# Kernel tuning notes

Measured on AMD Instinct MI355X. Metric: run time of the kernel, lower is better.

Reference implementation:

```python
"""One layer of a hybrid diffusion / flow-matching backbone (parallel head groups: FNet-style Fourier mixing + differential attention, then a ConvGLU channel mixer), run for two request groups with shared weights.

Inputs:
  x_prompt (BATCH, SEQ, D_MODEL)            context tokens of new requests (modulated by c_ctx)
  x_sample (DEC_BATCH, DEC_SEQ, D_MODEL)    noisy latent grid tokens (row = t // GRID_W, col = t % GRID_W)
  cache_k  (DEC_BATCH, DEPTH, N_DIFF_HEADS, PAST_LEN, 2, DIFF_HEAD_DIM)  cached QK-normed context keys (k1|k2)
  cache_v  (DEC_BATCH, DEPTH, N_DIFF_HEADS, PAST_LEN, DIFF_V_DIM)       cached context values
  c (DEC_BATCH, D_MODEL) conditioning, c_ctx (D_MODEL,) learned context modulation vector, then weights.
Outputs (tuple):
  y_prompt (BATCH, SEQ, D_MODEL)
  y_sample (DEC_BATCH, DEC_SEQ, D_MODEL)
  new_k    (BATCH, DEPTH, N_DIFF_HEADS, SEQ, 2, DIFF_HEAD_DIM)
  new_v    (BATCH, DEPTH, N_DIFF_HEADS, SEQ, DIFF_V_DIM)
"""
import math
import jax, jax.numpy as jnp
from jax import lax

D_MODEL = 1024
BATCH = 16
SEQ = 256
DEPTH = 1
DEC_BATCH = 8
DEC_SEQ = 1024
PAST_LEN = 512

GRID_W = 64
N_DIFF_HEADS = 6
DIFF_HEAD_DIM = 64
DIFF_V_DIM = 2 * DIFF_HEAD_DIM
N_FOURIER_HEADS = 4
FOURIER_HEAD_DIM = 64
D_FOURIER = N_FOURIER_HEADS * FOURIER_HEAD_DIM
D_ATTN = N_DIFF_HEADS * DIFF_V_DIM
D_MIX = D_FOURIER + D_ATTN
D_QK = N_DIFF_HEADS * 2 * DIFF_HEAD_DIM
D_IN = D_FOURIER + 2 * D_QK + D_ATTN
D_FF = 2816
CONV_W = 3
ROPE_THETA = 10000.0
EPS = 1e-6
Q_BLOCK = 128


def rmsnorm(x, g):
    xf = x.astype(jnp.float32)
    y = xf * lax.rsqrt(jnp.mean(xf * xf, axis=-1, keepdims=True) + EPS)
    return (y * g.astype(jnp.float32)).astype(x.dtype)


def ada_modulation(cond, w_ada, b_ada):
    m = jax.nn.silu(cond) @ w_ada + b_ada
    return jnp.split(m[:, None, :], 6, axis=-1)


def axial_rope_tables(n_tokens):
    rows = n_tokens // GRID_W
    row = jnp.repeat(jnp.arange(rows, dtype=jnp.float32), GRID_W)
    col = jnp.tile(jnp.arange(GRID_W, dtype=jnp.float32), rows)
    n_freq = DIFF_HEAD_DIM // 4
    inv = ROPE_THETA ** (-jnp.arange(n_freq, dtype=jnp.float32) / n_freq)
    ang_r = (row[:, None] * inv)[:, None, :]
    ang_c = (col[:, None] * inv)[:, None, :]
    return (jnp.cos(ang_r), jnp.sin(ang_r), jnp.cos(ang_c), jnp.sin(ang_c))


def rope_half(x, cos, sin):
    x1, x2 = jnp.split(x, 2, axis=-1)
    cos = cos.astype(x.dtype)
    sin = sin.astype(x.dtype)
    return jnp.concatenate([x1 * cos - x2 * sin, x2 * cos + x1 * sin], axis=-1)


def apply_axial_rope(x, cos_r, sin_r, cos_c, sin_c):
    xr, xc = jnp.split(x, 2, axis=-1)
    return jnp.concatenate([rope_half(xr, cos_r, sin_r), rope_half(xc, cos_c, sin_c)], axis=-1)


def fourier_mix(xf):
    B, S, _ = xf.shape
    z = xf.reshape(B, S, N_FOURIER_HEADS, FOURIER_HEAD_DIM).astype(jnp.float32)
    y = jnp.fft.fftn(z, axes=(1, 3), norm='ortho').real
    return y.reshape(B, S, D_FOURIER).astype(xf.dtype)


def diff_attention(q, k, v, lam):
    B, H, Sq = q.shape[:3]
    nb = Sq // Q_BLOCK
    qb = q.reshape(B, H, nb, Q_BLOCK, 2, DIFF_HEAD_DIM).transpose(2, 0, 1, 3, 4, 5)
    scale = DIFF_HEAD_DIM ** -0.5

    def block(qblk):
        s = jnp.einsum('bhqcd,bhkcd->bhcqk', qblk, k).astype(jnp.float32) * scale
        p = jax.nn.softmax(s, axis=-1)
        a = p[:, :, 0] - lam * p[:, :, 1]
        return jnp.einsum('bhqk,bhkd->bhqd', a.astype(v.dtype), v)

    o = lax.map(block, qb)
    return o.transpose(1, 2, 0, 3, 4).reshape(B, H, Sq, DIFF_V_DIM)


def conv_glu(h, w_gate, w_up, conv_w, conv_b, w_down):
    g = h @ w_gate
    gp = jnp.pad(g, ((0, 0), (1, 1), (0, 0)))
    g = gp[:, :-2] * conv_w[0] + gp[:, 1:-1] * conv_w[1] + gp[:, 2:] * conv_w[2] + conv_b
    return (jax.nn.silu(g) * (h @ w_up)) @ w_down


def trunk_layer(x, cond, lp, layer_idx, rope, k_ctx, v_ctx):
    (n1, n2, w_ada, b_ada, w_in, qg, kg, lq1, lk1, lq2, lk2, subg, w_out,
     w_gate, w_up, conv_w, conv_b, w_down) = lp
    B, S, _ = x.shape
    shift1, scale1, gate1, shift2, scale2, gate2 = ada_modulation(cond, w_ada, b_ada)

    h = rmsnorm(x, n1) * (1 + scale1) + shift1
    proj = h @ w_in
    xf, q, k, v = jnp.split(proj, [D_FOURIER, D_FOURIER + D_QK, D_FOURIER + 2 * D_QK], axis=-1)
    q = rmsnorm(q.reshape(B, S, N_DIFF_HEADS, 2, DIFF_HEAD_DIM), qg).transpose(0, 2, 1, 3, 4)
    k = rmsnorm(k.reshape(B, S, N_DIFF_HEADS, 2, DIFF_HEAD_DIM), kg).transpose(0, 2, 1, 3, 4)
    v = v.reshape(B, S, N_DIFF_HEADS, DIFF_V_DIM).transpose(0, 2, 1, 3)
    if rope is not None:
        q = apply_axial_rope(q, *rope)
        k = apply_axial_rope(k, *rope)
    if k_ctx is not None:
        k_all = jnp.concatenate([k, k_ctx.astype(k.dtype)], axis=2)
        v_all = jnp.concatenate([v, v_ctx.astype(v.dtype)], axis=2)
    else:
        k_all, v_all = k, v
    lam_init = 0.8 - 0.6 * math.exp(-0.3 * layer_idx)
    lam = (jnp.exp(jnp.sum(lq1.astype(jnp.float32) * lk1.astype(jnp.float32)))
           - jnp.exp(jnp.sum(lq2.astype(jnp.float32) * lk2.astype(jnp.float32))) + lam_init)
    o = diff_attention(q, k_all, v_all, lam)
    o = rmsnorm(o, subg) * (1.0 - lam_init)
    o = o.transpose(0, 2, 1, 3).reshape(B, S, D_ATTN)
    mix = jnp.concatenate([fourier_mix(xf), o], axis=-1) @ w_out
    x = x + gate1 * mix

    h2 = rmsnorm(x, n2) * (1 + scale2) + shift2
    x = x + gate2 * conv_glu(h2, w_gate, w_up, conv_w, conv_b, w_down)
    return x, k, v


def setup_inputs(seed: int = 0) -> dict:
    key = jax.random.key(seed)
    ks = jax.random.split(key, 26)
    f32 = jnp.float32

    def nrm(k, shape, s):
        return jax.random.normal(k, shape, f32) * s

    return {
        'x_prompt': nrm(ks[0], (BATCH, SEQ, D_MODEL), 1.0),
        'x_sample': nrm(ks[1], (DEC_BATCH, DEC_SEQ, D_MODEL), 1.0),
        'cache_k': nrm(ks[2], (DEC_BATCH, DEPTH, N_DIFF_HEADS, PAST_LEN, 2, DIFF_HEAD_DIM), 1.0),
        'cache_v': nrm(ks[3], (DEC_BATCH, DEPTH, N_DIFF_HEADS, PAST_LEN, DIFF_V_DIM), 1.0),
        'c': nrm(ks[4], (DEC_BATCH, D_MODEL), 1.0),
        'c_ctx': nrm(ks[5], (D_MODEL,), 1.0),
        'norm1_g': 1.0 + nrm(ks[6], (DEPTH, D_MODEL), 0.02),
        'norm2_g': 1.0 + nrm(ks[7], (DEPTH, D_MODEL), 0.02),
        'w_ada': nrm(ks[8], (DEPTH, D_MODEL, 6 * D_MODEL), 0.5 * D_MODEL ** -0.5),
        'b_ada': nrm(ks[9], (DEPTH, 6 * D_MODEL), 0.02),
        'w_in': nrm(ks[10], (DEPTH, D_MODEL, D_IN), D_MODEL ** -0.5),
        'q_norm_g': 1.0 + nrm(ks[11], (DEPTH, DIFF_HEAD_DIM), 0.02),
        'k_norm_g': 1.0 + nrm(ks[12], (DEPTH, DIFF_HEAD_DIM), 0.02),
        'lam_q1': nrm(ks[13], (DEPTH, DIFF_HEAD_DIM), 0.1),
        'lam_k1': nrm(ks[14], (DEPTH, DIFF_HEAD_DIM), 0.1),
        'lam_q2': nrm(ks[15], (DEPTH, DIFF_HEAD_DIM), 0.1),
        'lam_k2': nrm(ks[16], (DEPTH, DIFF_HEAD_DIM), 0.1),
        'subln_g': 1.0 + nrm(ks[17], (DEPTH, DIFF_V_DIM), 0.02),
        'w_out': nrm(ks[18], (DEPTH, D_MIX, D_MODEL), D_MIX ** -0.5),
        'w_gate': nrm(ks[19], (DEPTH, D_MODEL, D_FF), D_MODEL ** -0.5),
        'w_up': nrm(ks[20], (DEPTH, D_MODEL, D_FF), D_MODEL ** -0.5),
        'conv_w': nrm(ks[21], (DEPTH, CONV_W, D_FF), CONV_W ** -0.5),
        'conv_b': nrm(ks[22], (DEPTH, D_FF), 0.02),
        'w_down': nrm(ks[23], (DEPTH, D_FF, D_MODEL), D_FF ** -0.5),
    }


def reference(x_prompt, x_sample, cache_k, cache_v, c, c_ctx,
              norm1_g, norm2_g, w_ada, b_ada, w_in, q_norm_g, k_norm_g,
              lam_q1, lam_k1, lam_q2, lam_k2, subln_g, w_out,
              w_gate, w_up, conv_w, conv_b, w_down):
    rope = axial_rope_tables(x_sample.shape[1])
    y_p = x_prompt
    y_s = x_sample
    k_list, v_list = [], []
    for i in range(DEPTH):
        lp = (norm1_g[i], norm2_g[i], w_ada[i], b_ada[i], w_in[i], q_norm_g[i], k_norm_g[i],
              lam_q1[i], lam_k1[i], lam_q2[i], lam_k2[i], subln_g[i], w_out[i],
              w_gate[i], w_up[i], conv_w[i], conv_b[i], w_down[i])
        y_p, k_i, v_i = trunk_layer(y_p, c_ctx[None, :], lp, i, None, None, None)
        k_list.append(k_i)
        v_list.append(v_i)
        y_s, _, _ = trunk_layer(y_s, c, lp, i, rope, cache_k[:, i], cache_v[:, i])
    new_k = jnp.stack(k_list, axis=1)
    new_v = jnp.stack(v_list, axis=1)
    return (y_p, y_s, new_k, new_v)
```

## Files before the change

kernel.hip:

```cpp
#include <hip/hip_runtime.h>
#include <cstdio>
#include <cstdint>

#ifndef MK_N_LAUNCHES
#define MK_N_LAUNCHES 1
#endif
#define LAS __attribute__((address_space(3)))
#define GAS __attribute__((address_space(1)))
typedef unsigned short bf16_t;
typedef short bf16x8 __attribute__((ext_vector_type(8)));
typedef short s16x4 __attribute__((ext_vector_type(4)));
typedef float f32x2 __attribute__((ext_vector_type(2)));
typedef float f32x4 __attribute__((ext_vector_type(4)));
typedef float f32x16 __attribute__((ext_vector_type(16)));
typedef unsigned u32x2 __attribute__((ext_vector_type(2)));
typedef unsigned u32x4 __attribute__((ext_vector_type(4)));
typedef __bf16 bf16x2_t __attribute__((ext_vector_type(2)));
typedef GAS unsigned gu32;
#define RLX_AGENT __ATOMIC_RELAXED, __HIP_MEMORY_SCOPE_AGENT
#define LDS_WAIT() asm volatile("s_waitcnt lgkmcnt(0)" ::: "memory")
#define VM_WAIT() asm volatile("s_waitcnt vmcnt(0)" ::: "memory")
__device__ __forceinline__ unsigned pk2(float lo, float hi) { f32x2 v = {lo, hi}; bf16x2_t b = __builtin_convertvector(v, bf16x2_t); return __builtin_bit_cast(unsigned, b); }
__device__ __forceinline__ bf16_t f2bf(float x) { return (bf16_t)(pk2(x, 0.f) & 0xffffu); }
__device__ __forceinline__ float wave_sum(float v) {
#pragma unroll
    for (int o = 1; o < 64; o <<= 1) v += __shfl_xor(v, o);
    return v;
}
__device__ __forceinline__ float wave_max(float v) {
#pragma unroll
    for (int o = 1; o < 64; o <<= 1) v = fmaxf(v, __shfl_xor(v, o));
    return v;
}

constexpr int DM = 1024, NTOK = 12288, NTOK_P = 4096, NH = 6;
constexpr int SP = 256, SS = 1024, SKS = 1536, PAST = 512;
constexpr int DIN = 2560, DFF = 2816, KOUT = 1280, NGU = 5632, NADA = 6144;
constexpr float EPS = 1e-6f;
constexpr float C2 = 0.125f * 1.4426950408889634f;
constexpr float ONE_M_LAMINIT = 0.8f, LAM_INIT = 0.2f;

constexpr size_t MiB = 1u << 20;
constexpr size_t WS_CTL = 0, CTL_ZERO_BYTES = 1 * MiB;
constexpr size_t WS_ADA = 1 * MiB;
constexpr size_t WS_BIAS2 = 1 * MiB + 256 * 1024;
constexpr size_t WS_ROPE = 1 * MiB + 512 * 1024;
constexpr size_t WS_SSQ = 2 * MiB;
constexpr size_t WS_WIN = 3 * MiB;
constexpr size_t WS_WOUT = 8 * MiB;
constexpr size_t WS_WGU = 11 * MiB;
constexpr size_t WS_WDN = 22 * MiB;
constexpr size_t WS_DFTS = 28 * MiB;
constexpr size_t WS_DFTP = 32 * MiB;
constexpr size_t WS_H = 33 * MiB;
constexpr size_t WS_XFT_P = 58 * MiB, WS_XFT_S = 60 * MiB;
constexpr size_t WS_Q_P = 64 * MiB, WS_Q_S = 70 * MiB;
constexpr size_t WS_K_P = 82 * MiB, WS_K_S = 88 * MiB;
constexpr size_t WS_V_P = 106 * MiB, WS_V_S = 112 * MiB;
constexpr size_t WS_MIX = 130 * MiB;
constexpr size_t WS_G = 58 * MiB, WS_U = 124 * MiB;
constexpr size_t WS_END = 190 * MiB;
constexpr int CW_TMO = 0, CW_CODE = 1, CW_KMAX = 64, CW_BAR = 4096;

constexpr int RING_OFF = 0, RING_BYTES = 131072;
constexpr int ATT_WSC_OFF = RING_BYTES;
constexpr int LDSCTL_OFF = RING_BYTES + 2048, MISC_OFF = LDSCTL_OFF + 320;
constexpr int LDS_BYTES = 147456;
constexpr int NWAVES = 8;
namespace pg8 {
#define PG8_LAS __attribute__((address_space(3)))
typedef unsigned short bf16_t;
typedef short bf16x8 __attribute__((ext_vector_type(8)));
typedef float f32x4 __attribute__((ext_vector_type(4)));
typedef unsigned u32x4 __attribute__((ext_vector_type(4)));
constexpr int BM = 256, BK = 64, HALF = 128, HTB = HALF * BK * 2  , STAGE_BYTES = 8 * HTB, NXCD = 8, WGM = 8;

__host__ __device__ __forceinline__ int lds_byte(int r, int c) { const int st = (r >> 4) * 2 + (c >> 5), rr = r & 15, cc = c & 31, ob = rr * 64 + cc * 2; return st * 1024 + (ob ^ (((ob >> 9) & 1) << 5)); }
__host__ __device__ __forceinline__ void stage_rc(int b, int& R, int& C) { const int st = b / 1024, sb = b % 1024, swz = sb ^ (((sb >> 9) & 1) << 5); R = (st >> 1) * 16 + swz / 64; C = (st & 1) * 32 + (swz % 64) / 2; }
__host__ __device__ __forceinline__ int perm32(int rho) { const int n = rho >> 4, i = rho & 15; return 8 * (i >> 2) + 4 * n + (i & 3); }

struct Unit { int pm, pn; };
struct Gemm { const bf16_t* A; const bf16_t* Bt; int M, N, K; };

struct StaticOrder {
    int nM, nN, nwg, G, c;
    __host__ __device__ void init(int M, int N, int G_, int c_) { nM = M / BM; nN = N / BM; nwg = nM * nN; G = G_; c = c_; }
    __host__ __device__ bool next(int i, Unit& u) const {
        const long L = (long)i * G + c; if (L >= nwg) return false;
        int wgid = (int)L; { const int q = nwg / NXCD, r = nwg % NXCD, xcd = wgid % NXCD, off = wgid / NXCD; wgid = (xcd < r ? xcd * (q + 1) : r * (q + 1) + (xcd - r) * q) + off; }
        const int nig = WGM * nN, gid = wgid / nig, fm = gid * WGM, gsz = (nM - fm) < WGM ? (nM - fm) : WGM;
        u.pm = fm + ((wgid % nig) % gsz); u.pn = (wgid % nig) / gsz; return true;
    }
    __device__ __forceinline__ void a_ready(const Unit&) const {}
    __device__ __forceinline__ void done(const Unit&) const {}
};

__device__ __forceinline__ unsigned cvt_pk_bf16(float lo, float hi) { unsigned r; asm volatile("v_cvt_pk_bf16_f32 %0, %1, %2" : "=v"(r) : "v"(lo), "v"(hi)); return r; }
template <class Epi, class Sched, bool ALIGN_EPI = false, bool SP2 = false>
__device__ __forceinline__ void gemm_phase(PG8_LAS unsigned char* lds, const Gemm g, const Sched& S, const Epi& E) {
    const int tid = threadIdx.x, wid = __builtin_amdgcn_readfirstlane(tid >> 6), lane = tid & 63, wr = wid >> 2, wc = wid & 3, fr = lane & 15, fq = lane >> 4;
    const int K = g.K, nt = K / BK;
    unsigned voffA[2], voffB[2];
#pragma unroll
    for (int i = 0; i < 2; ++i) { int R, C; stage_rc(tid * 16 + i * 8192, R, C); const int Rb = Epi::PERM ? ((R & ~31) + perm32(R & 31)) : R;
        voffA[i] = (unsigned)(R * K + C) * 2u; voffB[i] = (unsigned)(Rb * K + C) * 2u; }
    const size_t kstep = (size_t)(BK * 2);
    const size_t hstep = (size_t)HALF * K * 2;
    const size_t tstep = 2 * hstep;
    const unsigned ldsw = (unsigned)wid * 1024u;
    const int aoff = lds_byte(wr * 64 + fr, fq * 8), boff = lds_byte(wc * 32 + fr, fq * 8);
#define PG8_SA(b, h) (((b) * 2 + (h)) * HTB)
#define PG8_SB(b, h) ((4 + (b) * 2 + (h)) * HTB)
#define PG8_STAGE(bufoff, gbase, voff) do { _Pragma("unroll") for (int _i = 0; _i < 2; ++_i) \
        __builtin_amdgcn_global_load_lds((const unsigned*)((const char*)(gbase) + (voff)[_i]), (PG8_LAS unsigned*)(lds + (bufoff) + ldsw + _i * 8192), 16, 0, 0); } while (0)
#define PG8_LDA(dst, b, h) do { _Pragma("unroll") for (int m = 0; m < 4; ++m) _Pragma("unroll") for (int k = 0; k < 2; ++k) dst[m][k] = *(const PG8_LAS bf16x8*)(lds + PG8_SA(b, h) + aoff + m * 2048 + k * 1024); } while (0)
#define PG8_LDB(dst, b, h) do { _Pragma("unroll") for (int n = 0; n < 2; ++n) _Pragma("unroll") for (int k = 0; k < 2; ++k) dst[n][k] = *(const PG8_LAS bf16x8*)(lds + PG8_SB(b, h) + boff + n * 2048 + k * 1024); } while (0)
#define PG8_MMA(ai, bj, At, Bt) do { __builtin_amdgcn_s_setprio(1); _Pragma("unroll") for (int m = 0; m < 4; ++m) _Pragma("unroll") for (int n = 0; n < 2; ++n) _Pragma("unroll") for (int k = 0; k < 2; ++k) \
        acc[ai][bj][m][n] = __builtin_amdgcn_mfma_f32_16x16x32_bf16(Bt[n][k], At[m][k], acc[ai][bj][m][n], 0, 0, 0); __builtin_amdgcn_s_setprio(0); } while (0)
#define PG8_WAIT_V(n) asm volatile("s_waitcnt vmcnt(" #n ")" ::: "memory")
#define PG8_WAIT_L(n) asm volatile("s_waitcnt lgkmcnt(" #n ")" ::: "memory")
#define PG8_BAR __builtin_amdgcn_s_barrier()
#define PG8_SCHED __builtin_amdgcn_sched_barrier(0)
    Unit cur, nxt; int ui = 0;
    if (!S.next(0, cur)) return;
    f32x4 acc[2][2][4][2];
#pragma unroll
    for (int a = 0; a < 2; ++a)
#pragma unroll
        for (int b = 0; b < 2; ++b)
#pragma unroll
            for (int m = 0; m < 4; ++m)
#pragma unroll
                for (int n = 0; n < 2; ++n) acc[a][b][m][n] = (f32x4){0.f, 0.f, 0.f, 0.f};
    bf16x8 At[4][2], B0[2][2], B1[2][2];
    const char* cA = (const char*)g.A + (size_t)cur.pm * tstep; const char* cB = (const char*)g.Bt + (size_t)cur.pn * tstep;
    S.a_ready(cur);
    if constexpr (SP2) {
        PG8_STAGE(PG8_SB(0, 0), cB, voffB); PG8_STAGE(PG8_SB(0, 1), cB + hstep, voffB); PG8_STAGE(PG8_SA(0, 0), cA, voffA); PG8_STAGE(PG8_SA(0, 1), cA + hstep, voffA);
        if (wr == 1) PG8_BAR;
        PG8_WAIT_V(2); PG8_BAR;
        PG8_STAGE(PG8_SB(1, 0), cB + kstep, voffB); PG8_STAGE(PG8_SA(1, 0), cA + kstep, voffA); PG8_STAGE(PG8_SB(1, 1), cB + hstep + kstep, voffB);
        PG8_WAIT_V(6); PG8_BAR;
    } else {
        PG8_STAGE(PG8_SB(0, 0), cB, voffB); PG8_STAGE(PG8_SA(0, 0), cA, voffA); PG8_STAGE(PG8_SB(0, 1), cB + hstep, voffB); PG8_STAGE(PG8_SA(0, 1), cA + hstep, voffA);
        if (wr == 1) PG8_BAR;
        PG8_WAIT_V(4); PG8_BAR;
        PG8_STAGE(PG8_SB(1, 0), cB + kstep, voffB); PG8_STAGE(PG8_SA(1, 0), cA + kstep, voffA); PG8_STAGE(PG8_SB(1, 1), cB + hstep + kstep, voffB);
        PG8_WAIT_V(6); PG8_BAR;
    }
    for (;;) {
        const bool has_next = S.next(ui + 1, nxt);
        const char* nA = has_next ? (const char*)g.A + (size_t)nxt.pm * tstep : cA; const char* nB = has_next ? (const char*)g.Bt + (size_t)nxt.pn * tstep : cB;
        for (int t = 0; t < nt; t += 2) {
            const bool last = (t == nt - 2);
            const char* a1 = cA + (size_t)(t + 1) * kstep;
            const char* a2 = last ? nA : cA + (size_t)(t + 2) * kstep; const char* b2 = last ? nB : cB + (size_t)(t + 2) * kstep;
            const char* a3 = a2 + kstep; const char* b3 = b2 + kstep;
            if (last && has_next) S.a_ready(nxt);
            if constexpr (SP2) {
            PG8_LDB(B0, 0, 0); PG8_LDB(B1, 0, 1); PG8_SCHED; PG8_LDA(At, 0, 0); PG8_STAGE(PG8_SA(1, 1), a1 + hstep, voffA);
            PG8_WAIT_V(8); PG8_WAIT_L(0); PG8_BAR; PG8_MMA(0, 0, At, B0); PG8_MMA(0, 1, At, B1); PG8_BAR; PG8_SCHED;
            PG8_LDA(At, 0, 1); PG8_STAGE(PG8_SB(0, 0), b2, voffB); PG8_STAGE(PG8_SB(0, 1), b2 + hstep, voffB); PG8_STAGE(PG8_SA(0, 0), a2, voffA);
            PG8_WAIT_V(8); PG8_WAIT_L(0); PG8_BAR; PG8_MMA(1, 0, At, B0); PG8_MMA(1, 1, At, B1); PG8_BAR; PG8_SCHED;
            PG8_LDB(B0, 1, 0); PG8_LDB(B1, 1, 1); PG8_SCHED; PG8_LDA(At, 1, 0); PG8_STAGE(PG8_SA(0, 1), a2 + hstep, voffA);
            PG8_WAIT_V(8); PG8_WAIT_L(0); PG8_BAR; PG8_MMA(0, 0, At, B0); PG8_MMA(0, 1, At, B1); PG8_BAR; PG8_SCHED;
            PG8_LDA(At, 1, 1); PG8_STAGE(PG8_SB(1, 0), b3, voffB); PG8_STAGE(PG8_SB(1, 1), b3 + hstep, voffB); PG8_STAGE(PG8_SA(1, 0), a3, voffA);
            PG8_WAIT_V(8); PG8_WAIT_L(0); PG8_BAR; PG8_MMA(1, 0, At, B0); PG8_MMA(1, 1, At, B1); PG8_BAR; PG8_SCHED;
            } else {
            PG8_LDB(B0, 0, 0); PG8_SCHED; PG8_LDA(At, 0, 0); PG8_STAGE(PG8_SA(1, 1), a1 + hstep, voffA);
            PG8_WAIT_L(8); PG8_BAR; PG8_WAIT_L(0); PG8_MMA(0, 0, At, B0); PG8_BAR; PG8_SCHED;
            PG8_LDB(B1, 0, 1); PG8_STAGE(PG8_SB(0, 0), b2, voffB);
            PG8_BAR; PG8_WAIT_L(0); PG8_MMA(0, 1, At, B1); PG8_BAR;
            PG8_LDA(At, 0, 1); PG8_STAGE(PG8_SA(0, 0), a2, voffA);
            PG8_BAR; PG8_WAIT_L(0); PG8_MMA(1, 0, At, B0); PG8_BAR; PG8_SCHED;
            PG8_STAGE(PG8_SB(0, 1), b2 + hstep, voffB);
            PG8_WAIT_V(6); PG8_BAR; PG8_MMA(1, 1, At, B1); PG8_BAR;
            PG8_LDB(B0, 1, 0); PG8_SCHED; PG8_LDA(At, 1, 0); PG8_STAGE(PG8_SA(0, 1), a2 + hstep, voffA);
            PG8_WAIT_L(8); PG8_BAR; PG8_WAIT_L(0); PG8_MMA(0, 0, At, B0); PG8_BAR; PG8_SCHED;
            PG8_LDB(B1, 1, 1); PG8_STAGE(PG8_SB(1, 0), b3, voffB);
            PG8_BAR; PG8_WAIT_L(0); PG8_MMA(0, 1, At, B1); PG8_BAR;
            PG8_LDA(At, 1, 1); PG8_STAGE(PG8_SA(1, 0), a3, voffA);
            PG8_BAR; PG8_WAIT_L(0); PG8_MMA(1, 0, At, B0); PG8_BAR; PG8_SCHED;
            PG8_STAGE(PG8_SB(1, 1), b3 + hstep, voffB);
            PG8_WAIT_V(6); PG8_BAR; PG8_MMA(1, 1, At, B1); PG8_BAR;
            }
        }
        if constexpr (ALIGN_EPI) { if (wr == 0) PG8_BAR; }
        if constexpr (!Epi::AFTER_DRAIN) { E(acc, cur, wr, wc, fr, fq); S.done(cur); }
        if (!has_next) break;
#pragma unroll
        for (int a = 0; a < 2; ++a)
#pragma unroll
            for (int b = 0; b < 2; ++b)
#pragma unroll
                for (int m = 0; m < 4; ++m)
#pragma unroll
                    for (int n = 0; n < 2; ++n) acc[a][b][m][n] = (f32x4){0.f, 0.f, 0.f, 0.f};
        cur = nxt; cA = nA; cB = nB; ++ui;
        if constexpr (ALIGN_EPI) { if (wr == 1) PG8_BAR; }
    }
    PG8_WAIT_V(0);
    if constexpr (!ALIGN_EPI) { if (wr == 0) PG8_BAR; }
    PG8_BAR;
    if constexpr (Epi::AFTER_DRAIN) { E.fused(acc, cur, wr, wc, fr, fq, lds, wid, lane); S.done(cur); }
#undef PG8_SA
#undef PG8_SB
#undef PG8_STAGE
#undef PG8_LDA
#undef PG8_LDB
#undef PG8_MMA
#undef PG8_WAIT_V
#undef PG8_WAIT_L
#undef PG8_BAR
#undef PG8_SCHED
}
}
#define XB_TMO      128
#define XB_XCNT(j)  (256  + 64 * (j))
#define XB_XSUB(j)  (1280 + 64 * (j))
#define XB_XGEN(j)  (2304 + 64 * (j))
#define XB_TOP      3328
#define XB_TOPGEN   3392
#define XCD_BAR_WORDS 3456
#define XB_SPIN_CAP (1u << 18)

__device__ __forceinline__ unsigned xb_ld(unsigned* p)              { return __hip_atomic_load(p, __ATOMIC_RELAXED, __HIP_MEMORY_SCOPE_AGENT); }
__device__ __forceinline__ unsigned xb_add(unsigned* p, unsigned v) { return __hip_atomic_fetch_add(p, v, __ATOMIC_RELAXED, __HIP_MEMORY_SCOPE_AGENT); }
__device__ __forceinline__ unsigned xb_xcc_id() { return (unsigned)__builtin_amdgcn_s_getreg((3 << 11) | 20) & 0xFu; }
#define XB_SPIN(cond, bar) do { unsigned _sp = 0; while (cond) { __builtin_amdgcn_s_sleep(1); \
    if ((++_sp & 255u) == 0u) { if (xb_ld(&(bar)[XB_TMO])) break; if (_sp > XB_SPIN_CAP) { atomicAdd(&(bar)[XB_TMO], 1u); break; } } } } while (0)

struct XcdBarrier {
    unsigned* bar; unsigned x;
    volatile LAS unsigned* st;
};

__device__ __forceinline__ XcdBarrier xcd_barrier_post(unsigned* bar, volatile LAS unsigned* st) {
    XcdBarrier b; b.bar = bar; b.x = xb_xcc_id(); b.st = st;
    if (threadIdx.x == 0) (void)xb_add(&bar[XB_XCNT(b.x)], 1u);
    return b;
}
__device__ __forceinline__ void xcd_barrier_complete(unsigned* bar, unsigned x, unsigned& nloc, unsigned& nx) {
    const unsigned G = gridDim.x * gridDim.y * gridDim.z;
    unsigned sum, cnt, mine, sp = 0u;
    for (;;) {
        sum = 0u; cnt = 0u; mine = 0u;
#pragma unroll
        for (unsigned j = 0; j < 16; ++j) { const unsigned c = xb_ld(&bar[XB_XCNT(j)]); sum += c; cnt += (c > 0u) ? 1u : 0u; mine = (j == x) ? c : mine; }
        if (sum == G) break;
        __builtin_amdgcn_s_sleep(1);
        if ((++sp & 255u) == 0u) { if (xb_ld(&bar[XB_TMO])) break; if (sp > XB_SPIN_CAP) { atomicAdd(&bar[XB_TMO], 1u); break; } }
    }
    nloc = mine > 0u ? mine : 1u; nx = cnt > 0u ? cnt : 1u;
}

__device__ __forceinline__ void xcd_barrier(const XcdBarrier& b) {
    asm volatile("s_waitcnt vmcnt(0)" ::: "memory");
    __syncthreads();
    if (threadIdx.x == 0) {
        unsigned* bar = b.bar;
        __builtin_amdgcn_s_waitcnt(0);
        unsigned nloc = b.st[0], nx = b.st[1];
        if (nloc == 0u) { xcd_barrier_complete(bar, b.x, nloc, nx); b.st[0] = nloc; b.st[1] = nx; }
        const unsigned old = xb_add(&bar[XB_XSUB(b.x)], 1u);
        const unsigned gen = old / nloc;
        if (old + 1u == (gen + 1u) * nloc) {
            __builtin_amdgcn_fence(__ATOMIC_RELEASE, "agent");
            asm volatile("s_waitcnt vmcnt(0)" ::: "memory");
            const unsigned og = xb_add(&bar[XB_TOP], 1u);
            const unsigned tg = og / nx;
            if (og + 1u == (tg + 1u) * nx) xb_add(&bar[XB_TOPGEN], 1u);
            else XB_SPIN(xb_ld(&bar[XB_TOPGEN]) == tg, bar);
            __builtin_amdgcn_fence(__ATOMIC_ACQUIRE, "agent");
            xb_add(&bar[XB_XGEN(b.x)], 1u);
            asm volatile("s_waitcnt vmcnt(0)" ::: "memory");
        } else {
            XB_SPIN(xb_ld(&bar[XB_XGEN(b.x)]) == gen, bar);
            __builtin_amdgcn_fence(__ATOMIC_ACQUIRE, "agent");
            asm volatile("s_waitcnt vmcnt(0)" ::: "memory");
        }
    }
    __syncthreads();
}
namespace attn {
constexpr int V_OFF = 0, K_OFF = 32768, EX_OFF = 65536;
#define ATT_KSWZ(row, colB) ((row) * 128 + ((colB) ^ ((((row) >> 1) & 7) << 4)))
#define ATT_SBAR() __builtin_amdgcn_sched_barrier(0)
__device__ __forceinline__ int crow(int r, int hi) { return (r & 3) + 8 * (r >> 2) + 4 * hi; }
__device__ __forceinline__ int v_st(int k, int c) { const int kk = (k & ~0xC) | ((k & 4) << 1) | ((k & 8) >> 1); return ((kk >> 3) * 4 + (c >> 5)) * 512 + ((kk & 7) * 32 + (c & 31)) * 2; }
__device__ __forceinline__ int v_rd_base(int lane) { return ((lane & 3) << 3) | (((lane >> 2) & 3) << 6) | (((lane >> 4) & 1) << 5) | (((lane >> 5) & 1) << 8); }
constexpr int v_rd_off(int d0, int ks, int half) { return d0 * 512 + ks * 4096 + half * 2048; }
template <int OFF> __device__ __forceinline__ s16x4 tr_read(int vb) {
    s16x4 r; asm volatile("ds_read_b64_tr_b16 %0, %1 offset:%2" : "=&v"(r) : "v"(vb), "i"(OFF) : "memory"); return r;
}
template <int D0> __device__ __forceinline__ void pv_one(f32x16& od, int vb, bf16x8 pa0, bf16x8 pa1, bf16x8 pa2, bf16x8 pa3) {
    const s16x4 l0 = tr_read<v_rd_off(D0, 0, 0)>(vb), h0 = tr_read<v_rd_off(D0, 0, 1)>(vb), l1 = tr_read<v_rd_off(D0, 1, 0)>(vb), h1 = tr_read<v_rd_off(D0, 1, 1)>(vb);
    const s16x4 l2 = tr_read<v_rd_off(D0, 2, 0)>(vb), h2 = tr_read<v_rd_off(D0, 2, 1)>(vb), l3 = tr_read<v_rd_off(D0, 3, 0)>(vb), h3 = tr_read<v_rd_off(D0, 3, 1)>(vb);
    asm volatile("s_waitcnt lgkmcnt(0)" ::: "memory"); ATT_SBAR();
#define ATT_PK(L, H) (bf16x8){L[0], L[1], L[2], L[3], H[0], H[1], H[2], H[3]}
    od = __builtin_amdgcn_mfma_f32_32x32x16_bf16(pa0, ATT_PK(l0, h0), od, 0, 0, 0);
    od = __builtin_amdgcn_mfma_f32_32x32x16_bf16(pa1, ATT_PK(l1, h1), od, 0, 0, 0);
    od = __builtin_amdgcn_mfma_f32_32x32x16_bf16(pa2, ATT_PK(l2, h2), od, 0, 0, 0);
    od = __builtin_amdgcn_mfma_f32_32x32x16_bf16(pa3, ATT_PK(l3, h3), od, 0, 0, 0);
#undef ATT_PK
}
__device__ __forceinline__ void pv_all(f32x16* o, int vb, bf16x8 pa0, bf16x8 pa1, bf16x8 pa2, bf16x8 pa3) {
    pv_one<0>(o[0], vb, pa0, pa1, pa2, pa3); pv_one<1>(o[1], vb, pa0, pa1, pa2, pa3); pv_one<2>(o[2], vb, pa0, pa1, pa2, pa3); pv_one<3>(o[3], vb, pa0, pa1, pa2, pa3);
}
__device__ __forceinline__ void qkt(f32x16& p0, f32x16& p1, const LAS unsigned char* Kt, const bf16x8* qr, float negref, int r32, int hi) {
#pragma unroll
    for (int r = 0; r < 16; ++r) { p0[r] = negref; p1[r] = negref; }
#pragma unroll
    for (int d0 = 0; d0 < 4; ++d0) { const int cb = (d0 * 16 + hi * 8) * 2;
        const bf16x8 b0 = *(const LAS bf16x8*)(Kt + ATT_KSWZ(r32, cb));
        const bf16x8 b1 = *(const LAS bf16x8*)(Kt + ATT_KSWZ(32 + r32, cb));
        p0 = __builtin_amdgcn_mfma_f32_32x32x16_bf16(b0, qr[d0], p0, 0, 0, 0);
        p1 = __builtin_amdgcn_mfma_f32_32x32x16_bf16(b1, qr[d0], p1, 0, 0, 0); }
}
__device__ __forceinline__ void exp_half(f32x16& p) {
#pragma unroll
    for (int r = 0; r < 16; ++r) p[r] = __builtin_amdgcn_exp2f(p[r]);
}
__device__ __forceinline__ void finish_sm(f32x16& p0, f32x16& p1, float& l_reg, bf16x8& pa0, bf16x8& pa1, bf16x8& pa2, bf16x8& pa3) {
    exp_half(p1);
    float ps = 0.f;
#pragma unroll
    for (int r = 0; r < 16; ++r) ps += p0[r];
#pragma unroll
    for (int r = 0; r < 16; ++r) ps += p1[r];
    l_reg += ps;
#define ATT_PK4(P, BASE, OUT) do { unsigned a0 = pk2(P[BASE + 0], P[BASE + 1]), a1 = pk2(P[BASE + 2], P[BASE + 3]);   \
    unsigned b0 = pk2(P[BASE + 4], P[BASE + 5]), b1 = pk2(P[BASE + 6], P[BASE + 7]);                              \
    auto r0 = __builtin_amdgcn_permlane32_swap(a0, b0, false, false); auto r1 = __builtin_amdgcn_permlane32_swap(a1, b1, false, false); \
    u32x4 w = {r0[0], r1[0], r0[1], r1[1]}; OUT = __builtin_bit_cast(bf16x8, w); } while (0)
    ATT_PK4(p0, 0, pa0); ATT_PK4(p0, 8, pa1); ATT_PK4(p1, 0, pa2); ATT_PK4(p1, 8, pa3);
#undef ATT_PK4
}

__device__ __forceinline__ void attn_unit(LAS unsigned char* lds, const bf16_t* __restrict__ Qh, const bf16_t* __restrict__ Kh, const bf16_t* __restrict__ Vh,
                                          int Sq, int Sk, int q0, bf16_t* __restrict__ outp, float lam, float negref, const float* __restrict__ subg) {
    const int tid = threadIdx.x, wid = __builtin_amdgcn_readfirstlane(tid >> 6), lane = tid & 63, r32 = lane & 31, hi = lane >> 5;
    const int comp = wid >> 2, qs = wid & 3;
    LAS unsigned char* V_lds = lds + V_OFF; LAS unsigned char* K_lds = lds + K_OFF;
    LAS float* wsf = (LAS float*)(lds + ATT_WSC_OFF) + wid * 64;
    bf16x8 qr[4];
    { const bf16_t* Qw = Qh + ((size_t)comp * Sq + q0 + qs * 32 + r32) * 64 + hi * 8;
#pragma unroll
      for (int d0 = 0; d0 < 4; ++d0) qr[d0] = *(const bf16x8*)(Qw + d0 * 16); }
    const int krow = tid >> 3, kcb = (tid & 7) * 16, kst = ATT_KSWZ(krow, kcb);
    const int sr = tid >> 4, sc = (tid & 15) * 8, vst0 = v_st(sr, sc), vst1 = v_st(32 + sr, sc);
    const bf16_t* Kg0 = Kh + tid * 8; const bf16_t* Kg1 = Kh + (size_t)Sk * 64 + tid * 8;
    const bf16_t* Vg0 = Vh + (size_t)sr * 128 + sc; const bf16_t* Vg1 = Vh + (size_t)(32 + sr) * 128 + sc;
    const int vb0 = (int)(unsigned)(uintptr_t)V_lds + v_rd_base(lane);
    const LAS unsigned char* Kc = K_lds + comp * 8192;
    bf16x8 sE_k0, sE_k1, sE_v0, sE_v1;
#define ATT_SLOAD(S, j) do { S##_k0 = *(const bf16x8*)(Kg0 + (size_t)(j) * 4096); S##_k1 = *(const bf16x8*)(Kg1 + (size_t)(j) * 4096); \
    S##_v0 = *(const bf16x8*)(Vg0 + (size_t)(j) * 8192); S##_v1 = *(const bf16x8*)(Vg1 + (size_t)(j) * 8192); } while (0)
#define ATT_SWRITE(b, S) do { *(LAS bf16x8*)(V_lds + (b) * 16384 + vst0) = S##_v0; *(LAS bf16x8*)(V_lds + (b) * 16384 + vst1) = S##_v1; \
    *(LAS bf16x8*)(K_lds + (b) * 16384 + kst) = S##_k0; *(LAS bf16x8*)(K_lds + (b) * 16384 + 8192 + kst) = S##_k1; } while (0)
#define ATT_SWAIT() asm volatile("s_waitcnt vmcnt(0)" ::: "memory")
    float l_reg = 0.f; f32x16 o[4];
#pragma unroll
    for (int d = 0; d < 4; ++d)
#pragma unroll
        for (int r = 0; r < 16; ++r) o[d][r] = 0.f;
    f32x16 pA0, pA1, pB0, pB1; bf16x8 pa0, pa1, pa2, pa3; const int NT = Sk / 64;
    ATT_SLOAD(sE, 0); asm volatile("s_waitcnt vmcnt(0)" ::: "memory"); ATT_SWRITE(0, sE); __syncthreads();
    qkt(pA0, pA1, Kc, qr, negref, r32, hi); exp_half(pA0);
    ATT_SLOAD(sE, 1);
    ATT_SWAIT(); ATT_SWRITE(1, sE); __syncthreads();
    for (int j = 1; j + 1 < NT; j += 2) {
        ATT_SBAR(); qkt(pB0, pB1, Kc + 16384, qr, negref, r32, hi);
        finish_sm(pA0, pA1, l_reg, pa0, pa1, pa2, pa3); ATT_SBAR();
        ATT_SLOAD(sE, j + 1); ATT_SBAR();
        pv_all(o, vb0, pa0, pa1, pa2, pa3); exp_half(pB0);
        __syncthreads(); ATT_SWAIT(); ATT_SWRITE(0, sE);
        __syncthreads();
        ATT_SBAR(); qkt(pA0, pA1, Kc, qr, negref, r32, hi);
        finish_sm(pB0, pB1, l_reg, pa0, pa1, pa2, pa3); ATT_SBAR();
        ATT_SLOAD(sE, j + 2); ATT_SBAR();
        pv_all(o, vb0 + 16384, pa0, pa1, pa2, pa3); exp_half(pA0);
        __syncthreads(); ATT_SWAIT(); ATT_SWRITE(1, sE);
        __syncthreads();
    }
    ATT_SBAR(); qkt(pB0, pB1, Kc + 16384, qr, negref, r32, hi);
    finish_sm(pA0, pA1, l_reg, pa0, pa1, pa2, pa3); ATT_SBAR();
    pv_all(o, vb0, pa0, pa1, pa2, pa3); exp_half(pB0);
    finish_sm(pB0, pB1, l_reg, pa0, pa1, pa2, pa3); ATT_SBAR();
    pv_all(o, vb0 + 16384, pa0, pa1, pa2, pa3);
#undef ATT_SLOAD
#undef ATT_SWRITE
#undef ATT_SWAIT
    { auto rr = __builtin_amdgcn_permlane32_swap(__float_as_uint(l_reg), __float_as_uint(l_reg), false, false); l_reg = __uint_as_float(rr[0]) + __uint_as_float(rr[1]); }
    int lz = lane; asm volatile("" : "+v"(lz));
    const int r32e = lz & 31, hie = lz >> 5;
    if (hie == 0) wsf[r32e] = l_reg;
    LDS_WAIT();
    float rli[16];
#pragma unroll
    for (int r = 0; r < 16; ++r) rli[r] = 1.0f / wsf[(r & 3) + 8 * (r >> 2) + 4 * hie];
    LAS float* ex = (LAS float*)(lds + EX_OFF) + qs * 4096;
    LAS float* exl = ex + lz;
    if (comp == 1) {
#pragma unroll
        for (int d0 = 0; d0 < 4; ++d0)
#pragma unroll
            for (int r = 0; r < 16; ++r) exl[(d0 * 16 + r) * 64] = o[d0][r] * rli[r];
    }
    __syncthreads();
    if (comp == 0) {
#pragma unroll
        for (int d0 = 0; d0 < 4; ++d0)
#pragma unroll
            for (int r = 0; r < 16; ++r) o[d0][r] = o[d0][r] * rli[r] - lam * exl[(d0 * 16 + r) * 64];
        LDS_WAIT(); asm volatile("" ::: "memory");
        LAS float* wb[4];
#pragma unroll
        for (int q = 0; q < 4; ++q) { const int rq = q + 4 * hie; wb[q] = ex + rq * 128 + (r32e ^ (rq << 2)); }
#pragma unroll
        for (int d0 = 0; d0 < 4; ++d0)
#pragma unroll
            for (int r = 0; r < 16; ++r) wb[r & 3][(r >> 2) * 1024 + d0 * 32] = o[d0][r];
        LDS_WAIT(); asm volatile("" ::: "memory");
        const int row2 = lz >> 1, half = lz & 1, x3 = (row2 & 7) << 2;
        const LAS float* rb = ex + row2 * 128 + 64 * half;
        f32x4 v[16]; float ss = 0.f;
#pragma unroll
        for (int i = 0; i < 16; ++i) { v[i] = *(const LAS f32x4*)(rb + ((4 * i) ^ x3)); ss += (v[i][0] * v[i][0] + v[i][1] * v[i][1]) + (v[i][2] * v[i][2] + v[i][3] * v[i][3]); }
        ss += __shfl_xor(ss, 1);
        const float rinv = rsqrtf(ss * (1.0f / 128.0f) + EPS) * ONE_M_LAMINIT;
        bf16_t* orow = outp + (size_t)(q0 + qs * 32 + row2) * KOUT + 64 * half;
        const float* sg = subg + 64 * half;
#pragma unroll
        for (int i = 0; i < 8; ++i) { const f32x4 g0 = *(const f32x4*)(sg + 8 * i), g1 = *(const f32x4*)(sg + 8 * i + 4); const f32x4 a = v[2 * i] * rinv * g0, b = v[2 * i + 1] * rinv * g1;
            u32x4 w; w.x = pk2(a[0], a[1]); w.y = pk2(a[2], a[3]); w.z = pk2(b[0], b[1]); w.w = pk2(b[2], b[3]); *(u32x4*)(orow + 8 * i) = w; }
    }
}
#undef ATT_KSWZ
#undef ATT_SBAR
}
struct Params {
    const float *x_p, *x_s, *cache_k, *cache_v, *c, *c_ctx, *n1, *n2, *w_ada, *b_ada, *w_in, *qg, *kg, *lq1, *lk1, *lq2, *lk2, *subg, *w_out, *w_gate, *w_up, *conv_w, *conv_b, *w_down;
    float* out; unsigned char* ws; int ph_lo, ph_hi, li, pad;
};
__device__ __forceinline__ int invperm32(int c) { return 16 * ((c >> 2) & 1) + 4 * (c >> 3) + (c & 3); }
__device__ __forceinline__ int rowperm(int n) { return (n & ~31) | invperm32(n & 31); }
__device__ __forceinline__ const float* xrow_ptr(const Params& P, int m) { return m < NTOK_P ? P.x_p + (size_t)m * DM : P.x_s + (size_t)(m - NTOK_P) * DM; }
__device__ __forceinline__ int modrow_of_tile(int pm) { return pm < 16 ? 0 : 1 + ((pm - 16) >> 2); }

template <int NC> __device__ __forceinline__ void gemv9_slab(const LAS float* vec, LAS float* red, const float* __restrict__ W, int ldw, int c0, const float* __restrict__ bias, float* __restrict__ out, int ldo, int oc0, int tid) {
    constexpr int NCG = NC / 4, KPAR = 512 / NCG, KP = KPAR + 1;
    const int cg = tid % NCG, ks = tid / NCG;
    float a[9][4];
#pragma unroll
    for (int j = 0; j < 9; ++j)
#pragma unroll
        for (int e = 0; e < 4; ++e) a[j][e] = 0.f;
    if (ks < KPAR) {
#pragma unroll 4
        for (int k = ks; k < 1024; k += KPAR) {
            const f32x4 w = *(const f32x4*)(W + (size_t)k * ldw + c0 + 4 * cg);
#pragma unroll
            for (int j = 0; j < 9; ++j) { const float v = vec[j * 1024 + k]; a[j][0] += v * w[0]; a[j][1] += v * w[1]; a[j][2] += v * w[2]; a[j][3] += v * w[3]; }
        }
#pragma unroll
        for (int j = 0; j < 9; ++j)
#pragma unroll
            for (int e = 0; e < 4; ++e) red[(j * NC + cg * 4 + e) * KP + ks] = a[j][e];
    }
    __syncthreads();
    if (tid < 9 * NC) { float s = 0.f; for (int q = 0; q < KPAR; ++q) s += red[tid * KP + q]; const int j = tid / NC, c = tid % NC; out[(size_t)j * ldo + oc0 + c] = s + (bias ? bias[oc0 + c] : 0.f); }
    __syncthreads();
}
template <class DestRow>
__device__ __forceinline__ void transpose_item(const float* __restrict__ W, int ldw, int k0, int n0, bf16_t* __restrict__ WT, int ldt, int kd0, DestRow dest, LAS float* scr, int lane) {
#pragma unroll 8
    for (int i = 0; i < 32; ++i) { const int kk = 2 * i + (lane >> 5); scr[kk * 33 + (lane & 31)] = W[(size_t)(k0 + kk) * ldw + n0 + (lane & 31)]; }
    LDS_WAIT(); asm volatile("" ::: "memory");
    const int c = lane & 7;
#pragma unroll
    for (int j = 0; j < 4; ++j) { const int n = (lane >> 3) + 8 * j; const LAS float* s = scr + (8 * c) * 33 + n;
        u32x4 o; o.x = pk2(s[0 * 33], s[1 * 33]); o.y = pk2(s[2 * 33], s[3 * 33]); o.z = pk2(s[4 * 33], s[5 * 33]); o.w = pk2(s[6 * 33], s[7 * 33]);
        *(u32x4*)(WT + (size_t)dest(n0 + n) * ldt + kd0 + 8 * c) = o; }
    LDS_WAIT(); asm volatile("" ::: "memory");
}
struct DestIn { __device__ __forceinline__ int operator()(int n) const { const int tile = n >> 8, tc = n & 255; int p;
    if (tile == 0) p = tc; else if (tile <= 6) p = 128 * ((tc >> 5) & 1) + 32 * (tc >> 6) + (tc & 31); else p = rowperm(tc); return tile * 256 + p; } };
struct DestPerm { __device__ __forceinline__ int operator()(int n) const { return rowperm(n); } };
struct DestGU { int up; __device__ __forceinline__ int operator()(int f) const { return (f >> 7) * 256 + up * 128 + rowperm(f & 127); } };
__device__ __forceinline__ void fout_item(const float* __restrict__ w_out, bf16_t* __restrict__ WT, int h, int nb, LAS float* scr, int lane) {
#pragma unroll
    for (int i = 0; i < 16; ++i) { const int d = 4 * i + (lane >> 4), j = lane & 15; scr[d * 17 + j] = w_out[(size_t)(64 * h + d) * DM + 16 * nb + j]; }
    LAS float* ctab = scr + 1088; LAS float* stab = scr + 1152;
    ctab[lane] = __builtin_amdgcn_cosf((float)lane * (1.0f / 64.0f)); stab[lane] = __builtin_amdgcn_sinf((float)lane * (1.0f / 64.0f));
    LDS_WAIT(); asm volatile("" ::: "memory");
    float ac[16], as_[16];
#pragma unroll
    for (int j = 0; j < 16; ++j) { ac[j] = 0.f; as_[j] = 0.f; }
#pragma unroll 2
    for (int d = 0; d < 64; ++d) { const int idx = (d * lane) & 63; const float cv = ctab[idx], sv = stab[idx];
#pragma unroll
        for (int j = 0; j < 16; ++j) { const float w = scr[d * 17 + j]; ac[j] += cv * w; as_[j] += sv * w; } }
#pragma unroll
    for (int j = 0; j < 16; ++j) { const int row = rowperm(16 * nb + j);
        WT[(size_t)row * KOUT + 64 * h + lane] = f2bf(ac[j] * 0.125f); WT[(size_t)row * KOUT + 256 + 64 * h + lane] = f2bf(-as_[j] * 0.125f); }
    LDS_WAIT(); asm volatile("" ::: "memory");
}

constexpr int I_TIN = 16 * 80, I_TOUT = 12 * 32, I_TG = 16 * 88, I_TU = 16 * 88, I_TDN = 44 * 32, I_FOUT = 4 * 64, I_CK = 3072, I_CV = 3072, I_DFTS = 4096, I_DFTP = 256, I_ROPE = 1;
constexpr int P0_ITEMS = I_TIN + I_TOUT + I_TG + I_TU + I_TDN + I_FOUT + I_CK + I_CV + I_DFTS + I_DFTP + I_ROPE;
__device__ __forceinline__ void p0_prep(const Params& P, LAS unsigned char* lds, int tid, int lane, int wave, int vcu, int G) {
    unsigned char* ws = P.ws;
    LAS float* vec = (LAS float*)lds; LAS float* red = (LAS float*)(lds + 36864);
    for (int i = tid; i < 9 * 1024; i += 512) { const int j = i >> 10, k = i & 1023; const float x = (j == 0) ? P.c_ctx[k] : P.c[(j - 1) * 1024 + k]; vec[i] = x / (1.0f + expf(-x)); }
    __syncthreads();
    for (int s = blockIdx.x; s < NADA / 24; s += G) gemv9_slab<24>(vec, red, P.w_ada, NADA, 24 * s, P.b_ada, (float*)(ws + WS_ADA), NADA, 24 * s, tid);
    __syncthreads();
    LAS float* scr = (LAS float*)(lds + wave * 9216);
    bf16_t* Wt_in = (bf16_t*)(ws + WS_WIN); bf16_t* Wt_out = (bf16_t*)(ws + WS_WOUT); bf16_t* Wt_gu = (bf16_t*)(ws + WS_WGU); bf16_t* Wt_dn = (bf16_t*)(ws + WS_WDN);
    const int gw = vcu * NWAVES + wave, NGW = G * NWAVES;
    for (int it = gw; it < P0_ITEMS; it += NGW) {
        int r = it;
        if (r < I_TIN) { transpose_item(P.w_in, DIN, 64 * (r / 80), 32 * (r % 80), Wt_in, DM, 64 * (r / 80), DestIn{}, scr, lane); continue; } r -= I_TIN;
        if (r < I_TOUT) { const int kb = r >> 5, nb = r & 31; transpose_item(P.w_out, DM, 256 + 64 * kb, 32 * nb, Wt_out, KOUT, 512 + 64 * kb, DestPerm{}, scr, lane); continue; } r -= I_TOUT;
        if (r < I_TG) { transpose_item(P.w_gate, DFF, 64 * (r / 88), 32 * (r % 88), Wt_gu, DM, 64 * (r / 88), DestGU{0}, scr, lane); continue; } r -= I_TG;
        if (r < I_TU) { transpose_item(P.w_up, DFF, 64 * (r / 88), 32 * (r % 88), Wt_gu, DM, 64 * (r / 88), DestGU{1}, scr, lane); continue; } r -= I_TU;
        if (r < I_TDN) { const int kb = r >> 5, nb = r & 31; transpose_item(P.w_down, DM, 64 * kb, 32 * nb, Wt_dn, DFF, 64 * kb, DestPerm{}, scr, lane); continue; } r -= I_TDN;
        if (r < I_FOUT) { fout_item(P.w_out, Wt_out, r >> 6, r & 63, scr, lane); continue; } r -= I_FOUT;
        if (r < I_CK) {
            bf16_t* Ks = (bf16_t*)(ws + WS_K_S); float mx = 0.f;
#pragma unroll
            for (int j = 0; j < 4; ++j) { const int q4 = r * 256 + j * 64 + lane, e = q4 * 4; const f32x4 x = *(const f32x4*)(P.cache_k + e);
                const int d = e & 63, cc = (e >> 6) & 1, p = (e >> 7) & 511, bh = e >> 16;
                u32x2 w; w.x = pk2(x[0], x[1]); w.y = pk2(x[2], x[3]); *(u32x2*)(Ks + ((size_t)(bh * 2 + cc) * SKS + 1024 + p) * 64 + d) = w;
                float ss = (x[0] * x[0] + x[1] * x[1]) + (x[2] * x[2] + x[3] * x[3]);
                ss += __shfl_xor(ss, 1); ss += __shfl_xor(ss, 2); ss += __shfl_xor(ss, 4); ss += __shfl_xor(ss, 8); mx = fmaxf(mx, ss); }
            mx = wave_max(mx);
            if (lane == 0) atomicMax((unsigned*)(ws + WS_CTL) + CW_KMAX, __float_as_uint(mx));
            continue; } r -= I_CK;
        if (r < I_CV) {
            bf16_t* Vs = (bf16_t*)(ws + WS_V_S);
#pragma unroll
            for (int j = 0; j < 4; ++j) { const int q4 = r * 256 + j * 64 + lane, e = q4 * 4; const f32x4 x = *(const f32x4*)(P.cache_v + e);
                const int dv = e & 127, p = (e >> 7) & 511, bh = e >> 16;
                u32x2 w; w.x = pk2(x[0], x[1]); w.y = pk2(x[2], x[3]); *(u32x2*)(Vs + ((size_t)bh * SKS + 1024 + p) * 128 + dv) = w; }
            continue; } r -= I_CV;
        if (r < I_DFTS + I_DFTP) {
            const bool smp = r < I_DFTS; const int lg = smp ? 10 : 8, S = 1 << lg; const int item = smp ? r : r - I_DFTS; bf16_t* Dm = (bf16_t*)(ws + (smp ? WS_DFTS : WS_DFTP));
            const float sc = smp ? 0.03125f : 0.0625f, invS = 1.0f / (float)S; const int idx0 = item * 512 + lane * 8, f = idx0 >> lg, s0 = idx0 & (S - 1), kf = f & (S - 1); const bool isSin = f >= S;
            float v[8];
#pragma unroll
            for (int i = 0; i < 8; ++i) { const float fr = (float)((kf * (s0 + i)) & (S - 1)) * invS; v[i] = (isSin ? __builtin_amdgcn_sinf(fr) : __builtin_amdgcn_cosf(fr)) * sc; }
            u32x4 w; w.x = pk2(v[0], v[1]); w.y = pk2(v[2], v[3]); w.z = pk2(v[4], v[5]); w.w = pk2(v[6], v[7]); *(u32x4*)(Dm + idx0) = w;
            continue; } r -= I_DFTS + I_DFTP;
        {
            f32x2* T = (f32x2*)(ws + WS_ROPE);
#pragma unroll
            for (int j = 0; j < 16; ++j) { const int ent = j * 64 + lane, pos = ent >> 4, i = ent & 15; const float inv = powf(10000.0f, -(float)i * (1.0f / 16.0f)); const float ang = (float)pos * inv, rev = ang * 0.15915494309189535f;
                T[ent] = (f32x2){__builtin_amdgcn_cosf(rev), __builtin_amdgcn_sinf(rev)}; }
        }
    }
}

__device__ __forceinline__ void p1_norm(const Params& P, LAS unsigned char* lds, int tid, int lane, int wave, int vcu, int G) {
    unsigned char* ws = P.ws; const float* ada = (const float*)(ws + WS_ADA);
    LAS float* vec = (LAS float*)lds; LAS float* red = (LAS float*)(lds + 36864);
    for (int i = tid; i < 9 * 1024; i += 512) { const int j = i >> 10, k = i & 1023; vec[i] = ada[(size_t)j * NADA + 3072 + k]; }
    __syncthreads();
    for (int s = blockIdx.x; s < 352; s += G) { const int mat = s / 176, c0 = (s % 176) * 16;
        gemv9_slab<16>(vec, red, mat ? P.w_up : P.w_gate, DFF, c0, nullptr, (float*)(ws + WS_BIAS2), NGU, mat * DFF + c0, tid); }
    bf16_t* Hb = (bf16_t*)(ws + WS_H);
    const int gw = vcu * NWAVES + wave, NGW = G * NWAVES;
    for (int m = gw; m < NTOK; m += NGW) {
        const int mr = m < NTOK_P ? 0 : 1 + ((m - NTOK_P) >> 10);
        const f32x4* xr = (const f32x4*)xrow_ptr(P, m) + lane;
        f32x4 v[4]; float s = 0.f;
#pragma unroll
        for (int j = 0; j < 4; ++j) { v[j] = xr[64 * j]; s += (v[j][0] * v[j][0] + v[j][1] * v[j][1]) + (v[j][2] * v[j][2] + v[j][3] * v[j][3]); }
        const float rstd = rsqrtf(wave_sum(s) * (1.0f / DM) + EPS);
        const f32x4* g1 = (const f32x4*)P.n1 + lane; const f32x4* sh = (const f32x4*)(ada + (size_t)mr * NADA) + lane; const f32x4* scl = (const f32x4*)(ada + (size_t)mr * NADA + 1024) + lane;
        u32x2* o8 = (u32x2*)(Hb + (size_t)m * DM) + lane;
#pragma unroll
        for (int j = 0; j < 4; ++j) { const f32x4 hv = v[j] * rstd * g1[64 * j] * (scl[64 * j] + 1.0f) + sh[64 * j]; u32x2 w; w.x = pk2(hv[0], hv[1]); w.y = pk2(hv[2], hv[3]); o8[64 * j] = w; }
    }
}

using pg8::Unit;
struct EpiInProj {
    static constexpr bool PERM = false, AFTER_DRAIN = false;
    unsigned char* ws; float* newk; float* newv; const float* qg; const float* kg;
    __device__ __forceinline__ void operator()(const f32x4 (&acc)[2][2][4][2], const Unit& u, int wr, int wc, int fr_, int fq_) const {
        int fr = fr_, fq = fq_; asm volatile("" : "+v"(fr), "+v"(fq));
        const bool prompt = u.pm < 16; const int b = prompt ? u.pm : (u.pm - 16) >> 2; const int s0 = prompt ? 0 : ((u.pm - 16) & 3) * 256; const int S = prompt ? SP : SS, Sk = prompt ? SP : SKS;
        if (u.pn == 0) {
            bf16_t* base = (bf16_t*)(ws + (prompt ? WS_XFT_P : WS_XFT_S)) + (size_t)b * 256 * S;
#pragma unroll
            for (int ai = 0; ai < 2; ++ai)
#pragma unroll
                for (int m = 0; m < 4; ++m) { const int s = s0 + 128 * ai + 64 * wr + 16 * m + fr;
#pragma unroll
                    for (int bj = 0; bj < 2; ++bj)
#pragma unroll
                        for (int n = 0; n < 2; ++n)
#pragma unroll
                            for (int e = 0; e < 4; ++e) { const int ch = 128 * bj + 32 * wc + 16 * n + 4 * fq + e; base[(size_t)ch * S + s] = f2bf(acc[ai][bj][m][n][e]); } }
        } else if (u.pn <= 6) {
            const bool isq = u.pn <= 3; const int t = isq ? u.pn - 1 : u.pn - 4; const int head = 2 * t + (wc >> 1), comp = wc & 1;
            const float* gsrc = isq ? qg : kg; f32x4 g[2][2];
#pragma unroll
            for (int bj = 0; bj < 2; ++bj)
#pragma unroll
                for (int n = 0; n < 2; ++n) g[bj][n] = *(const f32x4*)(gsrc + 32 * bj + 16 * n + 4 * fq);
            bf16_t* dst = isq ? (bf16_t*)(ws + (prompt ? WS_Q_P : WS_Q_S)) + ((size_t)((b * NH + head) * 2 + comp) * S) * 64
                              : (bf16_t*)(ws + (prompt ? WS_K_P : WS_K_S)) + ((size_t)((b * NH + head) * 2 + comp) * Sk) * 64;
            const f32x2* rope = (const f32x2*)(ws + WS_ROPE);
#pragma unroll
            for (int ai = 0; ai < 2; ++ai)
#pragma unroll
                for (int m = 0; m < 4; ++m) { const int s = s0 + 128 * ai + 64 * wr + 16 * m + fr;
                    f32x4 v[2][2]; float ss = 0.f;
#pragma unroll
                    for (int bj = 0; bj < 2; ++bj)
#pragma unroll
                        for (int n = 0; n < 2; ++n) { v[bj][n] = acc[ai][bj][m][n]; ss += (v[bj][n][0] * v[bj][n][0] + v[bj][n][1] * v[bj][n][1]) + (v[bj][n][2] * v[bj][n][2] + v[bj][n][3] * v[bj][n][3]); }
                    ss += __shfl_xor(ss, 16); ss += __shfl_xor(ss, 32);
                    const float rinv = rsqrtf(ss * (1.0f / 64.0f) + EPS);
#pragma unroll
                    for (int bj = 0; bj < 2; ++bj)
#pragma unroll
                        for (int n = 0; n < 2; ++n) v[bj][n] = v[bj][n] * rinv * g[bj][n];
                    if (!prompt) {
#pragma unroll
                        for (int bj = 0; bj < 2; ++bj) { const int pos = bj == 0 ? (s >> 6) : (s & 63); const f32x4* tp = (const f32x4*)(rope + pos * 16 + 4 * fq); const f32x4 t0 = tp[0], t1 = tp[1];
                            const float cs[4] = {t0[0], t0[2], t1[0], t1[2]}, sn[4] = {t0[1], t0[3], t1[1], t1[3]};
#pragma unroll
                            for (int e = 0; e < 4; ++e) { const float x1 = v[bj][0][e], x2 = v[bj][1][e]; v[bj][0][e] = x1 * cs[e] - x2 * sn[e]; v[bj][1][e] = x2 * cs[e] + x1 * sn[e]; } }
                    }
                    if (!isq && prompt) { float* nk = newk + ((size_t)((b * NH + head) * SP + s) * 2 + comp) * 64 + 4 * fq;
#pragma unroll
                        for (int bj = 0; bj < 2; ++bj)
#pragma unroll
                            for (int n = 0; n < 2; ++n) *(f32x4*)(nk + 32 * bj + 16 * n) = v[bj][n]; }
                    const float osc = isq ? C2 : 1.0f; bf16_t* drow = dst + (size_t)s * 64 + 4 * fq;
#pragma unroll
                    for (int bj = 0; bj < 2; ++bj)
#pragma unroll
                        for (int n = 0; n < 2; ++n) { const f32x4 x = v[bj][n] * osc; u32x2 w; w.x = pk2(x[0], x[1]); w.y = pk2(x[2], x[3]); *(u32x2*)(drow + 32 * bj + 16 * n) = w; }
                }
        } else {
            const int t = u.pn - 7;
#pragma unroll
            for (int bj = 0; bj < 2; ++bj) { const int head = 2 * t + bj;
                bf16_t* dst = (bf16_t*)(ws + (prompt ? WS_V_P : WS_V_S)) + ((size_t)(b * NH + head) * Sk) * 128 + 32 * wc + 8 * fq;
                float* nv = newv + ((size_t)(b * NH + head) * SP) * 128 + 32 * wc + 8 * fq;
#pragma unroll
                for (int ai = 0; ai < 2; ++ai)
#pragma unroll
                    for (int m = 0; m < 4; ++m) { const int s = s0 + 128 * ai + 64 * wr + 16 * m + fr; const f32x4 a = acc[ai][bj][m][0], c = acc[ai][bj][m][1];
                        u32x4 w; w.x = pk2(a[0], a[1]); w.y = pk2(a[2], a[3]); w.z = pk2(c[0], c[1]); w.w = pk2(c[2], c[3]); *(u32x4*)(dst + (size_t)s * 128) = w;
                        if (prompt) { *(f32x4*)(nv + (size_t)s * 128) = a; *(f32x4*)(nv + (size_t)s * 128 + 4) = c; } } }
        }
    }
};
struct EpiFourier {
    static constexpr bool PERM = false, AFTER_DRAIN = false;
    bf16_t* mix; int S, tok0;
    __device__ __forceinline__ void operator()(const f32x4 (&acc)[2][2][4][2], const Unit& u, int wr, int wc, int fr_, int fq_) const {
        int fr = fr_, fq = fq_; asm volatile("" : "+v"(fr), "+v"(fq));
        const int f0 = u.pm * 256, part = f0 >= S ? 1 : 0; const int k0 = f0 - part * S;
#pragma unroll
        for (int ai = 0; ai < 2; ++ai)
#pragma unroll
            for (int m = 0; m < 4; ++m) { bf16_t* rowp = mix + (size_t)(tok0 + u.pn * S + k0 + 128 * ai + 64 * wr + 16 * m + fr) * KOUT + part * 256 + 32 * wc + 4 * fq;
#pragma unroll
                for (int bj = 0; bj < 2; ++bj)
#pragma unroll
                    for (int n = 0; n < 2; ++n) { const f32x4 x = acc[ai][bj][m][n]; u32x2 w; w.x = pk2(x[0], x[1]); w.y = pk2(x[2], x[3]); *(u32x2*)(rowp + 128 * bj + 16 * n) = w; } }
    }
};
struct EpiOut {
    static constexpr bool PERM = false, AFTER_DRAIN = false;
    Params P;
    __device__ __forceinline__ void operator()(const f32x4 (&acc)[2][2][4][2], const Unit& u, int wr, int wc, int fr_, int fq_) const {
        int fr = fr_, fq = fq_; asm volatile("" : "+v"(fr), "+v"(fq));
        const float* ada = (const float*)(P.ws + WS_ADA) + (size_t)modrow_of_tile(u.pm) * NADA; bf16_t* x1s = (bf16_t*)(P.ws + WS_H); float* ssq = (float*)(P.ws + WS_SSQ);
        const int c0 = u.pn * 256 + 32 * wc + 8 * fq;
        f32x4 g1[2][2], md[2][2];
#pragma unroll
        for (int bj = 0; bj < 2; ++bj)
#pragma unroll
            for (int n = 0; n < 2; ++n) { const int c = c0 + 128 * bj + 4 * n; g1[bj][n] = *(const f32x4*)(ada + 2048 + c); md[bj][n] = *(const f32x4*)(P.n2 + c) * (*(const f32x4*)(ada + 4096 + c) + 1.0f); }
#pragma unroll
        for (int ai = 0; ai < 2; ++ai)
#pragma unroll
            for (int m = 0; m < 4; ++m) { const int r = u.pm * 256 + 128 * ai + 64 * wr + 16 * m + fr; const float* xr = xrow_ptr(P, r) + c0; float* yr = P.out + (size_t)r * DM + c0; bf16_t* hr = x1s + (size_t)r * DM + c0;
                float ss = 0.f;
#pragma unroll
                for (int bj = 0; bj < 2; ++bj) { const f32x4 xa = *(const f32x4*)(xr + 128 * bj), xb = *(const f32x4*)(xr + 128 * bj + 4);
                    const f32x4 ya = xa + g1[bj][0] * acc[ai][bj][m][0], yb = xb + g1[bj][1] * acc[ai][bj][m][1];
                    *(f32x4*)(yr + 128 * bj) = ya; *(f32x4*)(yr + 128 * bj + 4) = yb;
                    ss += (ya[0] * ya[0] + ya[1] * ya[1]) + (ya[2] * ya[2] + ya[3] * ya[3]) + (yb[0] * yb[0] + yb[1] * yb[1]) + (yb[2] * yb[2] + yb[3] * yb[3]);
                    const f32x4 ha = ya * md[bj][0], hb = yb * md[bj][1]; u32x4 w; w.x = pk2(ha[0], ha[1]); w.y = pk2(ha[2], ha[3]); w.z = pk2(hb[0], hb[1]); w.w = pk2(hb[2], hb[3]); *(u32x4*)(hr + 128 * bj) = w; }
                ss += __shfl_xor(ss, 16); ss += __shfl_xor(ss, 32);
                if (fq == 0) ssq[(size_t)r * 16 + u.pn * 4 + wc] = ss; }
    }
};
struct EpiGU {
    static constexpr bool PERM = false, AFTER_DRAIN = false;
    unsigned char* ws;
    __device__ __forceinline__ void operator()(const f32x4 (&acc)[2][2][4][2], const Unit& u, int wr, int wc, int fr_, int fq_) const {
        int fr = fr_, fq = fq_; asm volatile("" : "+v"(fr), "+v"(fq));
        const float* b2 = (const float*)(ws + WS_BIAS2) + (size_t)modrow_of_tile(u.pm) * NGU; const float* ssq = (const float*)(ws + WS_SSQ);
        bf16_t* Gb = (bf16_t*)(ws + WS_G); bf16_t* Ub = (bf16_t*)(ws + WS_U);
        const int f0 = u.pn * 128 + 32 * wc + 8 * fq;
        const f32x4 bg0 = *(const f32x4*)(b2 + f0), bg1 = *(const f32x4*)(b2 + f0 + 4), bu0 = *(const f32x4*)(b2 + DFF + f0), bu1 = *(const f32x4*)(b2 + DFF + f0 + 4);
#pragma unroll
        for (int ai = 0; ai < 2; ++ai)
#pragma unroll
            for (int m = 0; m < 4; ++m) { const int r = u.pm * 256 + 128 * ai + 64 * wr + 16 * m + fr; const f32x4* sp = (const f32x4*)(ssq + (size_t)r * 16);
                const f32x4 s0 = sp[0], s1 = sp[1], s2 = sp[2], s3 = sp[3];
                const float tot = ((s0[0] + s0[1]) + (s0[2] + s0[3])) + ((s1[0] + s1[1]) + (s1[2] + s1[3])) + ((s2[0] + s2[1]) + (s2[2] + s2[3])) + ((s3[0] + s3[1]) + (s3[2] + s3[3]));
                const float rstd = rsqrtf(tot * (1.0f / DM) + EPS);
                const f32x4 ga = acc[ai][0][m][0] * rstd + bg0, gb = acc[ai][0][m][1] * rstd + bg1, ua = acc[ai][1][m][0] * rstd + bu0, ub = acc[ai][1][m][1] * rstd + bu1;
                u32x4 w; w.x = pk2(ga[0], ga[1]); w.y = pk2(ga[2], ga[3]); w.z = pk2(gb[0], gb[1]); w.w = pk2(gb[2], gb[3]); *(u32x4*)(Gb + (size_t)r * DFF + f0) = w;
                u32x4 z; z.x = pk2(ua[0], ua[1]); z.y = pk2(ua[2], ua[3]); z.z = pk2(ub[0], ub[1]); z.w = pk2(ub[2], ub[3]); *(u32x4*)(Ub + (size_t)r * DFF + f0) = z; }
    }
};
struct EpiDown {
    static constexpr bool PERM = false, AFTER_DRAIN = false;
    unsigned char* ws; float* out;
    __device__ __forceinline__ void operator()(const f32x4 (&acc)[2][2][4][2], const Unit& u, int wr, int wc, int fr_, int fq_) const {
        int fr = fr_, fq = fq_; asm volatile("" : "+v"(fr), "+v"(fq));
        const float* ada = (const float*)(ws + WS_ADA) + (size_t)modrow_of_tile(u.pm) * NADA;
        const int c0 = u.pn * 256 + 32 * wc + 8 * fq;
        f32x4 g2[2][2];
#pragma unroll
        for (int bj = 0; bj < 2; ++bj)
#pragma unroll
            for (int n = 0; n < 2; ++n) g2[bj][n] = *(const f32x4*)(ada + 5120 + c0 + 128 * bj + 4 * n);
#pragma unroll
        for (int ai = 0; ai < 2; ++ai)
#pragma unroll
            for (int m = 0; m < 4; ++m) { float* yr = out + (size_t)(u.pm * 256 + 128 * ai + 64 * wr + 16 * m + fr) * DM + c0;
#pragma unroll
                for (int bj = 0; bj < 2; ++bj)
#pragma unroll
                    for (int n = 0; n < 2; ++n) { f32x4* p = (f32x4*)(yr + 128 * bj + 4 * n); *p = *p + g2[bj][n] * acc[ai][bj][m][n]; } }
    }
};
struct OneUnitSched {
    int has; Unit u0;
    __device__ __forceinline__ bool next(int i, Unit& u) const { if (i > 0 || !has) return false; u = u0; return true; }
    __device__ __forceinline__ void a_ready(const Unit&) const {}
    __device__ __forceinline__ void done(const Unit&) const {}
};

__device__ __forceinline__ void p6_act(const Params& P, int tid, int G) {
    const bf16_t* Gb = (const bf16_t*)(P.ws + WS_G); bf16_t* Ub = (bf16_t*)(P.ws + WS_U);
    constexpr int CG = DFF / 8;
    const int rows_per = (NTOK + G - 1) / G;
    const int r_lo = blockIdx.x * rows_per, r_hi = (r_lo + rows_per < NTOK) ? r_lo + rows_per : NTOK;
    for (int it = r_lo * CG + tid; it < r_hi * CG; it += 512) {
        const int r = it / CG, f0 = (it % CG) * 8;
        const int sl = r < NTOK_P ? (r & 255) : ((r - NTOK_P) & 1023); const int last = r < NTOK_P ? 255 : 1023;
        const u32x4 zero = {0u, 0u, 0u, 0u};
        const u32x4 gm = *(const u32x4*)(Gb + (size_t)r * DFF + f0);
        const u32x4 gl = sl > 0 ? *(const u32x4*)(Gb + (size_t)(r - 1) * DFF + f0) : zero;
        const u32x4 gr = sl < last ? *(const u32x4*)(Gb + (size_t)(r + 1) * DFF + f0) : zero;
        const u32x4 uu = *(const u32x4*)(Ub + (size_t)r * DFF + f0);
        const f32x4 w0a = *(const f32x4*)(P.conv_w + f0), w0b = *(const f32x4*)(P.conv_w + f0 + 4), w1a = *(const f32x4*)(P.conv_w + DFF + f0), w1b = *(const f32x4*)(P.conv_w + DFF + f0 + 4);
        const f32x4 w2a = *(const f32x4*)(P.conv_w + 2 * DFF + f0), w2b = *(const f32x4*)(P.conv_w + 2 * DFF + f0 + 4), cba = *(const f32x4*)(P.conv_b + f0), cbb = *(const f32x4*)(P.conv_b + f0 + 4);
        float w0[8] = {w0a[0], w0a[1], w0a[2], w0a[3], w0b[0], w0b[1], w0b[2], w0b[3]}, w1[8] = {w1a[0], w1a[1], w1a[2], w1a[3], w1b[0], w1b[1], w1b[2], w1b[3]};
        float w2[8] = {w2a[0], w2a[1], w2a[2], w2a[3], w2b[0], w2b[1], w2b[2], w2b[3]}, cb[8] = {cba[0], cba[1], cba[2], cba[3], cbb[0], cbb[1], cbb[2], cbb[3]};
        float res[8];
#pragma unroll
        for (int i = 0; i < 8; ++i) { const unsigned sh = (i & 1) ? 0xffff0000u : 0u; const int wi = i >> 1;
            const float a = __uint_as_float((i & 1) ? (gl[wi] & sh) : (gl[wi] << 16)), b = __uint_as_float((i & 1) ? (gm[wi] & sh) : (gm[wi] << 16)), c = __uint_as_float((i & 1) ? (gr[wi] & sh) : (gr[wi] << 16));
            const float uv = __uint_as_float((i & 1) ? (uu[wi] & sh) : (uu[wi] << 16));
            const float x = a * w0[i] + b * w1[i] + c * w2[i] + cb[i];
            res[i] = x / (1.0f + __expf(-x)) * uv; }
        u32x4 o; o.x = pk2(res[0], res[1]); o.y = pk2(res[2], res[3]); o.z = pk2(res[4], res[5]); o.w = pk2(res[6], res[7]);
        *(u32x4*)(Ub + (size_t)r * DFF + f0) = o;
    }
}
constexpr int N_PHASES = 8;
constexpr int N_LAUNCHES = MK_N_LAUNCHES;
struct StridedSched {
    int n, first, stride, npm;
    __device__ __forceinline__ bool next(int i, Unit& u) const { const int idx = first + i * stride; if (idx >= n) return false; u.pm = idx % npm; u.pn = idx / npm; return true; }
    __device__ __forceinline__ void a_ready(const Unit&) const {}
    __device__ __forceinline__ void done(const Unit&) const {}
};
__device__ __forceinline__ bool attn_next(int vcu, int G, int i, int& kind, int& idx) {
    if (G == 256) {
        if (vcu < 128) { if (i >= 2) return false; kind = 0; idx = 2 * vcu + i; return true; }
        const int v = vcu - 128;
        if (i == 0) { kind = 0; idx = 256 + v; return true; }
        if (v < 64 || i > 3) return false;
        kind = 1; idx = 3 * (v - 64) + i - 1; return true;
    }
    const int l = vcu + i * G; if (l >= 576) return false;
    if (l < 384) { kind = 0; idx = l; } else { kind = 1; idx = l - 384; }
    return true;
}
__global__ void __launch_bounds__(NWAVES * 64, 2) mk_fwd(Params P) {
    extern __shared__ __attribute__((aligned(16))) unsigned char lds_raw[];
    LAS unsigned char* lds = (LAS unsigned char*)lds_raw;
    const int tid = threadIdx.x, lane = tid & 63, wave = __builtin_amdgcn_readfirstlane(tid >> 6);
    const int G = gridDim.x, bx = blockIdx.x, vcu = (G % 8 == 0) ? (bx % 8) * (G / 8) + bx / 8 : bx;
    volatile LAS unsigned* MISC = (volatile LAS unsigned*)(lds + MISC_OFF);
    unsigned char* ws = P.ws;
    unsigned* ctl = (unsigned*)(ws + WS_CTL);
    for (int u = tid; u < (LDS_BYTES - LDSCTL_OFF) / 4; u += NWAVES * 64) ((LAS unsigned*)(lds + LDSCTL_OFF))[u] = 0u;
    __syncthreads();
    XcdBarrier bar; bar.bar = ctl + CW_BAR; bar.x = 0; bar.st = nullptr;
    if (N_LAUNCHES == 1) bar = xcd_barrier_post(ctl + CW_BAR, MISC + 8);
#define GRID_BAR() do { if (N_LAUNCHES == 1) xcd_barrier(bar); } while (0)
    const int lo = P.ph_lo, hi = P.ph_hi;
#ifndef PHASE_MASK
#define PHASE_MASK 0xff
#endif
#define IN(k) (((PHASE_MASK >> (k)) & 1) && lo <= (k) && (k) < hi)
#define BOTH(k) (IN(k) && IN((k) + 1))

    if (IN(0)) { p0_prep(P, lds, tid, lane, wave, vcu, G); if (BOTH(0)) GRID_BAR(); }
    if (IN(1)) { p1_norm(P, lds, tid, lane, wave, vcu, G); if (BOTH(1)) GRID_BAR(); }
    if (IN(2)) {
        pg8::Gemm g{(const bf16_t*)(ws + WS_H), (const bf16_t*)(ws + WS_WIN), NTOK, DIN, DM}; pg8::StaticOrder S; S.init(NTOK, DIN, G, bx);
        EpiInProj E{ws, P.out + (size_t)NTOK * DM, P.out + (size_t)NTOK * DM + (size_t)16 * NH * SP * 128, P.qg, P.kg};
        pg8::gemm_phase<EpiInProj, pg8::StaticOrder, true, true>(lds + RING_OFF, g, S, E);
        if (BOTH(2)) GRID_BAR();
    }
    if (IN(3)) {
        float lam, negref;
        { const float a = wave_sum(P.lq1[lane] * P.lk1[lane]), b2 = wave_sum(P.lq2[lane] * P.lk2[lane]); lam = expf(a) - expf(b2) + LAM_INIT;
          const float gq = wave_max(fabsf(P.qg[lane])), gk = wave_max(fabsf(P.kg[lane]));
          const float kmax2 = __uint_as_float(__hip_atomic_load(ctl + CW_KMAX, RLX_AGENT)); const float kmax = fmaxf(8.0f * gk, sqrtf(kmax2));
          negref = -(C2 * 8.0f * gq * kmax * 1.01f + 0.25f); }
#ifndef ATTN_OFF
        for (int i = 0; ; ++i) {
            int kind, idx; if (!attn_next(vcu, G, i, kind, idx)) break;
            const int bh = kind ? idx >> 1 : idx >> 3, qb = kind ? idx & 1 : idx & 7, b = bh / NH, h = bh - b * NH;
            const int Sq = kind ? SP : SS, Sk = kind ? SP : SKS;
            const bf16_t* Qh = (const bf16_t*)(ws + (kind ? WS_Q_P : WS_Q_S)) + (size_t)bh * 2 * Sq * 64;
            const bf16_t* Kh = (const bf16_t*)(ws + (kind ? WS_K_P : WS_K_S)) + (size_t)bh * 2 * Sk * 64;
            const bf16_t* Vh = (const bf16_t*)(ws + (kind ? WS_V_P : WS_V_S)) + (size_t)bh * Sk * 128;
            bf16_t* outp = (bf16_t*)(ws + WS_MIX) + (size_t)((kind ? 0 : NTOK_P) + b * Sq) * KOUT + 512 + h * 128;
            attn::attn_unit(lds, Qh, Kh, Vh, Sq, Sk, qb * 128, outp, lam, negref, P.subg);
        }
#endif
#ifndef FOURIER_OFF
        __syncthreads();
        { pg8::Gemm g{(const bf16_t*)(ws + WS_DFTS), (const bf16_t*)(ws + WS_XFT_S), 2048, 2048, SS};
          StridedSched S = (G == 256) ? StridedSched{64, (vcu >= 128 && vcu < 192) ? vcu - 128 : 64, 64, 8} : StridedSched{64, vcu, G, 8};
          EpiFourier E{(bf16_t*)(ws + WS_MIX), SS, NTOK_P};
          pg8::gemm_phase<EpiFourier, StridedSched, true, true>(lds + RING_OFF, g, S, E); }
        __syncthreads();
        { pg8::Gemm g{(const bf16_t*)(ws + WS_DFTP), (const bf16_t*)(ws + WS_XFT_P), 512, 4096, SP};
          StridedSched S = (G == 256) ? StridedSched{32, (vcu >= 192 && vcu < 224) ? vcu - 192 : 32, 32, 2} : StridedSched{32, vcu, G, 2};
          EpiFourier E{(bf16_t*)(ws + WS_MIX), SP, 0};
          pg8::gemm_phase<EpiFourier, StridedSched, true, true>(lds + RING_OFF, g, S, E); }
#endif
        if (BOTH(3)) GRID_BAR();
    }
    if (IN(4)) {
        pg8::Gemm g{(const bf16_t*)(ws + WS_MIX), (const bf16_t*)(ws + WS_WOUT), NTOK, DM, KOUT}; pg8::StaticOrder S; S.init(NTOK, DM, G, bx);
        EpiOut E{P};
        pg8::gemm_phase<EpiOut, pg8::StaticOrder, true, true>(lds + RING_OFF, g, S, E);
        if (BOTH(4)) GRID_BAR();
    }
    if (IN(5)) {
        pg8::Gemm g{(const bf16_t*)(ws + WS_H), (const bf16_t*)(ws + WS_WGU), NTOK, NGU, DM}; pg8::StaticOrder S; S.init(NTOK, NGU, G, bx);
        EpiGU E{ws};
        pg8::gemm_phase<EpiGU, pg8::StaticOrder, true, true>(lds + RING_OFF, g, S, E);
        if (BOTH(5)) GRID_BAR();
    }
    if (IN(6)) { p6_act(P, tid, G); if (BOTH(6)) GRID_BAR(); }
    if (IN(7)) {
        pg8::Gemm g{(const bf16_t*)(ws + WS_U), (const bf16_t*)(ws + WS_WDN), NTOK, DM, DFF}; pg8::StaticOrder S; S.init(NTOK, DM, G, bx);
        EpiDown E{ws, P.out};
        pg8::gemm_phase<EpiDown, pg8::StaticOrder, true, true>(lds + RING_OFF, g, S, E);
    }
#undef IN
#undef BOTH
#undef GRID_BAR
}

extern "C" void kernel_launch(void* const* d_in, const int* in_sizes, int n_in, void* d_out, int out_size, void* d_ws, size_t ws_size, hipStream_t stream) {
    static int ok = 0;
    if (ok == 0) {
        if (n_in != 24 || ws_size < WS_END) { fprintf(stderr, "kernel_launch: expected 24 inputs and >= %zu bytes of workspace; got %d, %zu\n", (size_t)WS_END, n_in, ws_size); ok = -1; return; }
        if (hipFuncSetAttribute((const void*)mk_fwd, hipFuncAttributeMaxDynamicSharedMemorySize, LDS_BYTES) != hipSuccess) { fprintf(stderr, "kernel_launch: hipFuncSetAttribute failed\n"); ok = -1; return; }
        int per_cu = 0;
        if (hipOccupancyMaxActiveBlocksPerMultiprocessor(&per_cu, (const void*)mk_fwd, NWAVES * 64, LDS_BYTES) != hipSuccess || per_cu < 1) fprintf(stderr, "kernel_launch: note: occupancy query reports %d workgroups per CU\n", per_cu);
        (void)hipGetLastError();
        ok = 1;
    }
    if (ok < 0) return;
    (void)hipMemsetAsync((char*)d_ws + WS_CTL, 0, CTL_ZERO_BYTES, stream);
    Params a{};
    const float** pp = (const float**)&a;
    for (int i = 0; i < 24; ++i) pp[i] = (const float*)d_in[i];
    a.out = (float*)d_out; a.ws = (unsigned char*)d_ws;
    for (int li = 0; li < N_LAUNCHES; ++li) {
        a.ph_lo = (N_LAUNCHES == 1) ? 0 : li; a.ph_hi = (N_LAUNCHES == 1) ? N_PHASES : li + 1; a.li = li; a.pad = 0;
        hipLaunchKernelGGL(mk_fwd, dim3(256), dim3(NWAVES * 64), LDS_BYTES, stream, a);
        const hipError_t le = hipPeekAtLastError();
        if (le != hipSuccess) { fprintf(stderr, "kernel_launch: launch %d failed: %s\n", li, hipGetErrorName(le)); break; }
    }
}
```

Before: 661.3 us.

## Batch global loads ahead of use across prep, norm, epilogues and conv activation

```diff
diff --git a/kernel.hip b/kernel.hip
--- a/kernel.hip
+++ b/kernel.hip
@@ -457,11 +457,14 @@
 #pragma unroll
         for (int e = 0; e < 4; ++e) a[j][e] = 0.f;
     if (ks < KPAR) {
-#pragma unroll 4
-        for (int k = ks; k < 1024; k += KPAR) {
-            const f32x4 w = *(const f32x4*)(W + (size_t)k * ldw + c0 + 4 * cg);
-#pragma unroll
-            for (int j = 0; j < 9; ++j) { const float v = vec[j * 1024 + k]; a[j][0] += v * w[0]; a[j][1] += v * w[1]; a[j][2] += v * w[2]; a[j][3] += v * w[3]; }
+        constexpr int NI = (1024 + KPAR - 1) / KPAR;
+        f32x4 w[NI];
+#pragma unroll
+        for (int i = 0; i < NI; ++i) { const int k = ks + i * KPAR; w[i] = (k < 1024) ? *(const f32x4*)(W + (size_t)k * ldw + c0 + 4 * cg) : (f32x4){0.f, 0.f, 0.f, 0.f}; }
+#pragma unroll
+        for (int i = 0; i < NI; ++i) { const int k = ks + i * KPAR; const int kc = k < 1024 ? k : 1023;
+#pragma unroll
+            for (int j = 0; j < 9; ++j) { const float v = vec[j * 1024 + kc]; a[j][0] += v * w[i][0]; a[j][1] += v * w[i][1]; a[j][2] += v * w[i][2]; a[j][3] += v * w[i][3]; }
         }
 #pragma unroll
         for (int j = 0; j < 9; ++j)
@@ -474,8 +477,11 @@
 }
 template <class DestRow>
 __device__ __forceinline__ void transpose_item(const float* __restrict__ W, int ldw, int k0, int n0, bf16_t* __restrict__ WT, int ldt, int kd0, DestRow dest, LAS float* scr, int lane) {
-#pragma unroll 8
-    for (int i = 0; i < 32; ++i) { const int kk = 2 * i + (lane >> 5); scr[kk * 33 + (lane & 31)] = W[(size_t)(k0 + kk) * ldw + n0 + (lane & 31)]; }
+    float tv[32];
+#pragma unroll
+    for (int i = 0; i < 32; ++i) tv[i] = W[(size_t)(k0 + 2 * i + (lane >> 5)) * ldw + n0 + (lane & 31)];
+#pragma unroll
+    for (int i = 0; i < 32; ++i) scr[(2 * i + (lane >> 5)) * 33 + (lane & 31)] = tv[i];
     LDS_WAIT(); asm volatile("" ::: "memory");
     const int c = lane & 7;
 #pragma unroll
@@ -507,7 +513,7 @@
     LDS_WAIT(); asm volatile("" ::: "memory");
 }
 
-constexpr int I_TIN = 16 * 80, I_TOUT = 12 * 32, I_TG = 16 * 88, I_TU = 16 * 88, I_TDN = 44 * 32, I_FOUT = 4 * 64, I_CK = 3072, I_CV = 3072, I_DFTS = 4096, I_DFTP = 256, I_ROPE = 1;
+constexpr int I_TIN = 16 * 80, I_TOUT = 12 * 32, I_TG = 16 * 88, I_TU = 16 * 88, I_TDN = 44 * 32, I_FOUT = 4 * 64, I_CK = 768, I_CV = 768, I_DFTS = 4096, I_DFTP = 256, I_ROPE = 1;
 constexpr int P0_ITEMS = I_TIN + I_TOUT + I_TG + I_TU + I_TDN + I_FOUT + I_CK + I_CV + I_DFTS + I_DFTP + I_ROPE;
 __device__ __forceinline__ void p0_prep(const Params& P, LAS unsigned char* lds, int tid, int lane, int wave, int vcu, int G) {
     unsigned char* ws = P.ws;
@@ -529,8 +535,11 @@
         if (r < I_FOUT) { fout_item(P.w_out, Wt_out, r >> 6, r & 63, scr, lane); continue; } r -= I_FOUT;
         if (r < I_CK) {
             bf16_t* Ks = (bf16_t*)(ws + WS_K_S); float mx = 0.f;
-#pragma unroll
-            for (int j = 0; j < 4; ++j) { const int q4 = r * 256 + j * 64 + lane, e = q4 * 4; const f32x4 x = *(const f32x4*)(P.cache_k + e);
+            f32x4 xv[16];
+#pragma unroll
+            for (int j = 0; j < 16; ++j) xv[j] = *(const f32x4*)(P.cache_k + (size_t)(r * 1024 + j * 64 + lane) * 4);
+#pragma unroll
+            for (int j = 0; j < 16; ++j) { const int q4 = r * 1024 + j * 64 + lane, e = q4 * 4; const f32x4 x = xv[j];
                 const int d = e & 63, cc = (e >> 6) & 1, p = (e >> 7) & 511, bh = e >> 16;
                 u32x2 w; w.x = pk2(x[0], x[1]); w.y = pk2(x[2], x[3]); *(u32x2*)(Ks + ((size_t)(bh * 2 + cc) * SKS + 1024 + p) * 64 + d) = w;
                 float ss = (x[0] * x[0] + x[1] * x[1]) + (x[2] * x[2] + x[3] * x[3]);
@@ -540,8 +549,11 @@
             continue; } r -= I_CK;
         if (r < I_CV) {
             bf16_t* Vs = (bf16_t*)(ws + WS_V_S);
-#pragma unroll
-            for (int j = 0; j < 4; ++j) { const int q4 = r * 256 + j * 64 + lane, e = q4 * 4; const f32x4 x = *(const f32x4*)(P.cache_v + e);
+            f32x4 xv[16];
+#pragma unroll
+            for (int j = 0; j < 16; ++j) xv[j] = *(const f32x4*)(P.cache_v + (size_t)(r * 1024 + j * 64 + lane) * 4);
+#pragma unroll
+            for (int j = 0; j < 16; ++j) { const int q4 = r * 1024 + j * 64 + lane, e = q4 * 4; const f32x4 x = xv[j];
                 const int dv = e & 127, p = (e >> 7) & 511, bh = e >> 16;
                 u32x2 w; w.x = pk2(x[0], x[1]); w.y = pk2(x[2], x[3]); *(u32x2*)(Vs + ((size_t)bh * SKS + 1024 + p) * 128 + dv) = w; }
             continue; } r -= I_CV;
@@ -571,18 +583,28 @@
         gemv9_slab<16>(vec, red, mat ? P.w_up : P.w_gate, DFF, c0, nullptr, (float*)(ws + WS_BIAS2), NGU, mat * DFF + c0, tid); }
     bf16_t* Hb = (bf16_t*)(ws + WS_H);
     const int gw = vcu * NWAVES + wave, NGW = G * NWAVES;
+    f32x4 g1v[4];
+#pragma unroll
+    for (int j = 0; j < 4; ++j) g1v[j] = ((const f32x4*)P.n1)[lane + 64 * j];
+    f32x4 xv[4], shv[4], scv[4];
+#define P1_LOAD(m_) do { const int mr_ = (m_) < NTOK_P ? 0 : 1 + (((m_) - NTOK_P) >> 10); const f32x4* xr_ = (const f32x4*)xrow_ptr(P, (m_)) + lane; \
+        const f32x4* sh_ = (const f32x4*)(ada + (size_t)mr_ * NADA) + lane; const f32x4* sc_ = (const f32x4*)(ada + (size_t)mr_ * NADA + 1024) + lane; \
+        _Pragma("unroll") for (int j = 0; j < 4; ++j) { xv[j] = xr_[64 * j]; shv[j] = sh_[64 * j]; scv[j] = sc_[64 * j]; } } while (0)
+    if (gw < NTOK) P1_LOAD(gw);
     for (int m = gw; m < NTOK; m += NGW) {
-        const int mr = m < NTOK_P ? 0 : 1 + ((m - NTOK_P) >> 10);
-        const f32x4* xr = (const f32x4*)xrow_ptr(P, m) + lane;
-        f32x4 v[4]; float s = 0.f;
-#pragma unroll
-        for (int j = 0; j < 4; ++j) { v[j] = xr[64 * j]; s += (v[j][0] * v[j][0] + v[j][1] * v[j][1]) + (v[j][2] * v[j][2] + v[j][3] * v[j][3]); }
+        f32x4 v[4], shc[4], scc[4];
+#pragma unroll
+        for (int j = 0; j < 4; ++j) { v[j] = xv[j]; shc[j] = shv[j]; scc[j] = scv[j]; }
+        if (m + NGW < NTOK) P1_LOAD(m + NGW);
+        float s = 0.f;
+#pragma unroll
+        for (int j = 0; j < 4; ++j) s += (v[j][0] * v[j][0] + v[j][1] * v[j][1]) + (v[j][2] * v[j][2] + v[j][3] * v[j][3]);
         const float rstd = rsqrtf(wave_sum(s) * (1.0f / DM) + EPS);
-        const f32x4* g1 = (const f32x4*)P.n1 + lane; const f32x4* sh = (const f32x4*)(ada + (size_t)mr * NADA) + lane; const f32x4* scl = (const f32x4*)(ada + (size_t)mr * NADA + 1024) + lane;
         u32x2* o8 = (u32x2*)(Hb + (size_t)m * DM) + lane;
 #pragma unroll
-        for (int j = 0; j < 4; ++j) { const f32x4 hv = v[j] * rstd * g1[64 * j] * (scl[64 * j] + 1.0f) + sh[64 * j]; u32x2 w; w.x = pk2(hv[0], hv[1]); w.y = pk2(hv[2], hv[3]); o8[64 * j] = w; }
-    }
+        for (int j = 0; j < 4; ++j) { const f32x4 hv = v[j] * rstd * g1v[j] * (scc[j] + 1.0f) + shc[j]; u32x2 w; w.x = pk2(hv[0], hv[1]); w.y = pk2(hv[2], hv[3]); o8[64 * j] = w; }
+    }
+#undef P1_LOAD
 }
 
 using pg8::Unit;
@@ -615,9 +637,12 @@
                               : (bf16_t*)(ws + (prompt ? WS_K_P : WS_K_S)) + ((size_t)((b * NH + head) * 2 + comp) * Sk) * 64;
             const f32x2* rope = (const f32x2*)(ws + WS_ROPE);
 #pragma unroll
-            for (int ai = 0; ai < 2; ++ai)
+            for (int ai = 0; ai < 2; ++ai) {
 #pragma unroll
                 for (int m = 0; m < 4; ++m) { const int s = s0 + 128 * ai + 64 * wr + 16 * m + fr;
+                    f32x4 rt[2][2];
+#pragma unroll
+                    for (int bj = 0; bj < 2; ++bj) { const int pos = bj == 0 ? (s >> 6) : (s & 63); const f32x4* tp = (const f32x4*)(rope + pos * 16 + 4 * fq); rt[bj][0] = tp[0]; rt[bj][1] = tp[1]; }
                     f32x4 v[2][2]; float ss = 0.f;
 #pragma unroll
                     for (int bj = 0; bj < 2; ++bj)
@@ -631,7 +656,7 @@
                         for (int n = 0; n < 2; ++n) v[bj][n] = v[bj][n] * rinv * g[bj][n];
                     if (!prompt) {
 #pragma unroll
-                        for (int bj = 0; bj < 2; ++bj) { const int pos = bj == 0 ? (s >> 6) : (s & 63); const f32x4* tp = (const f32x4*)(rope + pos * 16 + 4 * fq); const f32x4 t0 = tp[0], t1 = tp[1];
+                        for (int bj = 0; bj < 2; ++bj) { const f32x4 t0 = rt[bj][0], t1 = rt[bj][1];
                             const float cs[4] = {t0[0], t0[2], t1[0], t1[2]}, sn[4] = {t0[1], t0[3], t1[1], t1[3]};
 #pragma unroll
                             for (int e = 0; e < 4; ++e) { const float x1 = v[bj][0][e], x2 = v[bj][1][e]; v[bj][0][e] = x1 * cs[e] - x2 * sn[e]; v[bj][1][e] = x2 * cs[e] + x1 * sn[e]; } }
@@ -646,7 +671,9 @@
                     for (int bj = 0; bj < 2; ++bj)
 #pragma unroll
                         for (int n = 0; n < 2; ++n) { const f32x4 x = v[bj][n] * osc; u32x2 w; w.x = pk2(x[0], x[1]); w.y = pk2(x[2], x[3]); *(u32x2*)(drow + 32 * bj + 16 * n) = w; }
+                    asm volatile("" ::: "memory");
                 }
+            }
         } else {
             const int t = u.pn - 7;
 #pragma unroll
@@ -691,18 +718,24 @@
 #pragma unroll
             for (int n = 0; n < 2; ++n) { const int c = c0 + 128 * bj + 4 * n; g1[bj][n] = *(const f32x4*)(ada + 2048 + c); md[bj][n] = *(const f32x4*)(P.n2 + c) * (*(const f32x4*)(ada + 4096 + c) + 1.0f); }
 #pragma unroll
-        for (int ai = 0; ai < 2; ++ai)
-#pragma unroll
-            for (int m = 0; m < 4; ++m) { const int r = u.pm * 256 + 128 * ai + 64 * wr + 16 * m + fr; const float* xr = xrow_ptr(P, r) + c0; float* yr = P.out + (size_t)r * DM + c0; bf16_t* hr = x1s + (size_t)r * DM + c0;
+        for (int am = 0; am < 4; ++am) { const int ai = am >> 1;
+            f32x4 xv[4][2][2];
+#pragma unroll
+            for (int m = 2 * (am & 1); m < 2 * (am & 1) + 2; ++m) { const int r = u.pm * 256 + 128 * ai + 64 * wr + 16 * m + fr; const float* xr = xrow_ptr(P, r) + c0;
+#pragma unroll
+                for (int bj = 0; bj < 2; ++bj) { xv[m][bj][0] = *(const f32x4*)(xr + 128 * bj); xv[m][bj][1] = *(const f32x4*)(xr + 128 * bj + 4); } }
+#pragma unroll
+            for (int m = 2 * (am & 1); m < 2 * (am & 1) + 2; ++m) { const int r = u.pm * 256 + 128 * ai + 64 * wr + 16 * m + fr; float* yr = P.out + (size_t)r * DM + c0; bf16_t* hr = x1s + (size_t)r * DM + c0;
                 float ss = 0.f;
 #pragma unroll
-                for (int bj = 0; bj < 2; ++bj) { const f32x4 xa = *(const f32x4*)(xr + 128 * bj), xb = *(const f32x4*)(xr + 128 * bj + 4);
-                    const f32x4 ya = xa + g1[bj][0] * acc[ai][bj][m][0], yb = xb + g1[bj][1] * acc[ai][bj][m][1];
+                for (int bj = 0; bj < 2; ++bj) {
+                    const f32x4 ya = xv[m][bj][0] + g1[bj][0] * acc[ai][bj][m][0], yb = xv[m][bj][1] + g1[bj][1] * acc[ai][bj][m][1];
                     *(f32x4*)(yr + 128 * bj) = ya; *(f32x4*)(yr + 128 * bj + 4) = yb;
                     ss += (ya[0] * ya[0] + ya[1] * ya[1]) + (ya[2] * ya[2] + ya[3] * ya[3]) + (yb[0] * yb[0] + yb[1] * yb[1]) + (yb[2] * yb[2] + yb[3] * yb[3]);
                     const f32x4 ha = ya * md[bj][0], hb = yb * md[bj][1]; u32x4 w; w.x = pk2(ha[0], ha[1]); w.y = pk2(ha[2], ha[3]); w.z = pk2(hb[0], hb[1]); w.w = pk2(hb[2], hb[3]); *(u32x4*)(hr + 128 * bj) = w; }
                 ss += __shfl_xor(ss, 16); ss += __shfl_xor(ss, 32);
                 if (fq == 0) ssq[(size_t)r * 16 + u.pn * 4 + wc] = ss; }
+        }
     }
 };
 struct EpiGU {
@@ -715,15 +748,21 @@
         const int f0 = u.pn * 128 + 32 * wc + 8 * fq;
         const f32x4 bg0 = *(const f32x4*)(b2 + f0), bg1 = *(const f32x4*)(b2 + f0 + 4), bu0 = *(const f32x4*)(b2 + DFF + f0), bu1 = *(const f32x4*)(b2 + DFF + f0 + 4);
 #pragma unroll
-        for (int ai = 0; ai < 2; ++ai)
+        for (int ai = 0; ai < 2; ++ai) {
+            f32x4 sv[4][4];
 #pragma unroll
             for (int m = 0; m < 4; ++m) { const int r = u.pm * 256 + 128 * ai + 64 * wr + 16 * m + fr; const f32x4* sp = (const f32x4*)(ssq + (size_t)r * 16);
-                const f32x4 s0 = sp[0], s1 = sp[1], s2 = sp[2], s3 = sp[3];
+#pragma unroll
+                for (int q = 0; q < 4; ++q) sv[m][q] = sp[q]; }
+#pragma unroll
+            for (int m = 0; m < 4; ++m) { const int r = u.pm * 256 + 128 * ai + 64 * wr + 16 * m + fr;
+                const f32x4 s0 = sv[m][0], s1 = sv[m][1], s2 = sv[m][2], s3 = sv[m][3];
                 const float tot = ((s0[0] + s0[1]) + (s0[2] + s0[3])) + ((s1[0] + s1[1]) + (s1[2] + s1[3])) + ((s2[0] + s2[1]) + (s2[2] + s2[3])) + ((s3[0] + s3[1]) + (s3[2] + s3[3]));
                 const float rstd = rsqrtf(tot * (1.0f / DM) + EPS);
                 const f32x4 ga = acc[ai][0][m][0] * rstd + bg0, gb = acc[ai][0][m][1] * rstd + bg1, ua = acc[ai][1][m][0] * rstd + bu0, ub = acc[ai][1][m][1] * rstd + bu1;
                 u32x4 w; w.x = pk2(ga[0], ga[1]); w.y = pk2(ga[2], ga[3]); w.z = pk2(gb[0], gb[1]); w.w = pk2(gb[2], gb[3]); *(u32x4*)(Gb + (size_t)r * DFF + f0) = w;
                 u32x4 z; z.x = pk2(ua[0], ua[1]); z.y = pk2(ua[2], ua[3]); z.z = pk2(ub[0], ub[1]); z.w = pk2(ub[2], ub[3]); *(u32x4*)(Ub + (size_t)r * DFF + f0) = z; }
+        }
     }
 };
 struct EpiDown {
@@ -739,13 +778,21 @@
 #pragma unroll
             for (int n = 0; n < 2; ++n) g2[bj][n] = *(const f32x4*)(ada + 5120 + c0 + 128 * bj + 4 * n);
 #pragma unroll
-        for (int ai = 0; ai < 2; ++ai)
+        for (int ai = 0; ai < 2; ++ai) {
+            f32x4 yv[4][2][2];
+#pragma unroll
+            for (int m = 0; m < 4; ++m) { const float* yr = out + (size_t)(u.pm * 256 + 128 * ai + 64 * wr + 16 * m + fr) * DM + c0;
+#pragma unroll
+                for (int bj = 0; bj < 2; ++bj)
+#pragma unroll
+                    for (int n = 0; n < 2; ++n) yv[m][bj][n] = *(const f32x4*)(yr + 128 * bj + 4 * n); }
 #pragma unroll
             for (int m = 0; m < 4; ++m) { float* yr = out + (size_t)(u.pm * 256 + 128 * ai + 64 * wr + 16 * m + fr) * DM + c0;
 #pragma unroll
                 for (int bj = 0; bj < 2; ++bj)
 #pragma unroll
-                    for (int n = 0; n < 2; ++n) { f32x4* p = (f32x4*)(yr + 128 * bj + 4 * n); *p = *p + g2[bj][n] * acc[ai][bj][m][n]; } }
+                    for (int n = 0; n < 2; ++n) *(f32x4*)(yr + 128 * bj + 4 * n) = yv[m][bj][n] + g2[bj][n] * acc[ai][bj][m][n]; }
+        }
     }
 };
 struct OneUnitSched {
@@ -755,32 +802,39 @@
     __device__ __forceinline__ void done(const Unit&) const {}
 };
 
+__device__ __forceinline__ float bf_lo(unsigned w) { return __uint_as_float(w << 16); }
+__device__ __forceinline__ float bf_hi(unsigned w) { return __uint_as_float(w & 0xffff0000u); }
 __device__ __forceinline__ void p6_act(const Params& P, int tid, int G) {
     const bf16_t* Gb = (const bf16_t*)(P.ws + WS_G); bf16_t* Ub = (bf16_t*)(P.ws + WS_U);
-    constexpr int CG = DFF / 8;
-    const int rows_per = (NTOK + G - 1) / G;
-    const int r_lo = blockIdx.x * rows_per, r_hi = (r_lo + rows_per < NTOK) ? r_lo + rows_per : NTOK;
-    for (int it = r_lo * CG + tid; it < r_hi * CG; it += 512) {
-        const int r = it / CG, f0 = (it % CG) * 8;
-        const int sl = r < NTOK_P ? (r & 255) : ((r - NTOK_P) & 1023); const int last = r < NTOK_P ? 255 : 1023;
+    constexpr int CG = DFF / 8, RPC = 36;
+    const int gt = blockIdx.x * 512 + tid, cg = gt % CG, r0 = (gt / CG) * RPC;
+    if (r0 < NTOK) {
+        const int r1 = (r0 + RPC < NTOK) ? r0 + RPC : NTOK, f0 = cg * 8;
+        float w0[8], w1[8], w2[8], cb[8];
+        { const f32x4 a0 = *(const f32x4*)(P.conv_w + f0), a1 = *(const f32x4*)(P.conv_w + f0 + 4), b0 = *(const f32x4*)(P.conv_w + DFF + f0), b1 = *(const f32x4*)(P.conv_w + DFF + f0 + 4);
+          const f32x4 c0 = *(const f32x4*)(P.conv_w + 2 * DFF + f0), c1 = *(const f32x4*)(P.conv_w + 2 * DFF + f0 + 4), d0 = *(const f32x4*)(P.conv_b + f0), d1 = *(const f32x4*)(P.conv_b + f0 + 4);
+#pragma unroll
+          for (int i = 0; i < 4; ++i) { w0[i] = a0[i]; w0[4 + i] = a1[i]; w1[i] = b0[i]; w1[4 + i] = b1[i]; w2[i] = c0[i]; w2[4 + i] = c1[i]; cb[i] = d0[i]; cb[4 + i] = d1[i]; } }
         const u32x4 zero = {0u, 0u, 0u, 0u};
-        const u32x4 gm = *(const u32x4*)(Gb + (size_t)r * DFF + f0);
-        const u32x4 gl = sl > 0 ? *(const u32x4*)(Gb + (size_t)(r - 1) * DFF + f0) : zero;
-        const u32x4 gr = sl < last ? *(const u32x4*)(Gb + (size_t)(r + 1) * DFF + f0) : zero;
-        const u32x4 uu = *(const u32x4*)(Ub + (size_t)r * DFF + f0);
-        const f32x4 w0a = *(const f32x4*)(P.conv_w + f0), w0b = *(const f32x4*)(P.conv_w + f0 + 4), w1a = *(const f32x4*)(P.conv_w + DFF + f0), w1b = *(const f32x4*)(P.conv_w + DFF + f0 + 4);
-        const f32x4 w2a = *(const f32x4*)(P.conv_w + 2 * DFF + f0), w2b = *(const f32x4*)(P.conv_w + 2 * DFF + f0 + 4), cba = *(const f32x4*)(P.conv_b + f0), cbb = *(const f32x4*)(P.conv_b + f0 + 4);
-        float w0[8] = {w0a[0], w0a[1], w0a[2], w0a[3], w0b[0], w0b[1], w0b[2], w0b[3]}, w1[8] = {w1a[0], w1a[1], w1a[2], w1a[3], w1b[0], w1b[1], w1b[2], w1b[3]};
-        float w2[8] = {w2a[0], w2a[1], w2a[2], w2a[3], w2b[0], w2b[1], w2b[2], w2b[3]}, cb[8] = {cba[0], cba[1], cba[2], cba[3], cbb[0], cbb[1], cbb[2], cbb[3]};
-        float res[8];
-#pragma unroll
-        for (int i = 0; i < 8; ++i) { const unsigned sh = (i & 1) ? 0xffff0000u : 0u; const int wi = i >> 1;
-            const float a = __uint_as_float((i & 1) ? (gl[wi] & sh) : (gl[wi] << 16)), b = __uint_as_float((i & 1) ? (gm[wi] & sh) : (gm[wi] << 16)), c = __uint_as_float((i & 1) ? (gr[wi] & sh) : (gr[wi] << 16));
-            const float uv = __uint_as_float((i & 1) ? (uu[wi] & sh) : (uu[wi] << 16));
-            const float x = a * w0[i] + b * w1[i] + c * w2[i] + cb[i];
-            res[i] = x / (1.0f + __expf(-x)) * uv; }
-        u32x4 o; o.x = pk2(res[0], res[1]); o.y = pk2(res[2], res[3]); o.z = pk2(res[4], res[5]); o.w = pk2(res[6], res[7]);
-        *(u32x4*)(Ub + (size_t)r * DFF + f0) = o;
+        u32x4 gp = r0 > 0 ? *(const u32x4*)(Gb + (size_t)(r0 - 1) * DFF + f0) : zero;
+        u32x4 gc = *(const u32x4*)(Gb + (size_t)r0 * DFF + f0);
+        for (int r = r0; r < r1; r += 4) {
+            u32x4 gn[4], uu[4];
+#pragma unroll
+            for (int i = 0; i < 4; ++i) { const int rn = (r + 1 + i < NTOK) ? r + 1 + i : NTOK - 1; gn[i] = *(const u32x4*)(Gb + (size_t)rn * DFF + f0); uu[i] = *(const u32x4*)(Ub + (size_t)(r + i) * DFF + f0); }
+#pragma unroll
+            for (int i = 0; i < 4; ++i) { const int rr = r + i; const int sl = rr < NTOK_P ? (rr & 255) : ((rr - NTOK_P) & 1023); const int last = rr < NTOK_P ? 255 : 1023;
+                const u32x4 gl = sl > 0 ? gp : zero, gr = sl < last ? gn[i] : zero;
+                float res[8];
+#pragma unroll
+                for (int q = 0; q < 4; ++q) {
+                    const float xl = bf_lo(gl[q]) * w0[2 * q] + bf_lo(gc[q]) * w1[2 * q] + bf_lo(gr[q]) * w2[2 * q] + cb[2 * q];
+                    const float xh = bf_hi(gl[q]) * w0[2 * q + 1] + bf_hi(gc[q]) * w1[2 * q + 1] + bf_hi(gr[q]) * w2[2 * q + 1] + cb[2 * q + 1];
+                    res[2 * q] = xl / (1.0f + __expf(-xl)) * bf_lo(uu[i][q]); res[2 * q + 1] = xh / (1.0f + __expf(-xh)) * bf_hi(uu[i][q]); }
+                u32x4 o; o.x = pk2(res[0], res[1]); o.y = pk2(res[2], res[3]); o.z = pk2(res[4], res[5]); o.w = pk2(res[6], res[7]);
+                *(u32x4*)(Ub + (size_t)rr * DFF + f0) = o;
+                gp = gc; gc = gn[i]; }
+        }
     }
 }
 constexpr int N_PHASES = 8;
@@ -813,9 +867,9 @@
     unsigned* ctl = (unsigned*)(ws + WS_CTL);
     for (int u = tid; u < (LDS_BYTES - LDSCTL_OFF) / 4; u += NWAVES * 64) ((LAS unsigned*)(lds + LDSCTL_OFF))[u] = 0u;
     __syncthreads();
-    XcdBarrier bar; bar.bar = ctl + CW_BAR; bar.x = 0; bar.st = nullptr;
-    if (N_LAUNCHES == 1) bar = xcd_barrier_post(ctl + CW_BAR, MISC + 8);
-#define GRID_BAR() do { if (N_LAUNCHES == 1) xcd_barrier(bar); } while (0)
+    XcdBarrier bar; bar.bar = ctl + CW_BAR + P.li * XCD_BAR_WORDS; bar.x = 0; bar.st = nullptr;
+    if (N_LAUNCHES != N_PHASES) bar = xcd_barrier_post(ctl + CW_BAR + P.li * XCD_BAR_WORDS, MISC + 8);
+#define GRID_BAR() do { if (N_LAUNCHES != N_PHASES) xcd_barrier(bar); } while (0)
     const int lo = P.ph_lo, hi = P.ph_hi;
 #ifndef PHASE_MASK
 #define PHASE_MASK 0xff
@@ -902,8 +956,14 @@
     const float** pp = (const float**)&a;
     for (int i = 0; i < 24; ++i) pp[i] = (const float*)d_in[i];
     a.out = (float*)d_out; a.ws = (unsigned char*)d_ws;
-    for (int li = 0; li < N_LAUNCHES; ++li) {
-        a.ph_lo = (N_LAUNCHES == 1) ? 0 : li; a.ph_hi = (N_LAUNCHES == 1) ? N_PHASES : li + 1; a.li = li; a.pad = 0;
+#ifdef PROBE_PHASE
+    const int nl = 2; const int plo[2] = {0, PROBE_PHASE}, phi[2] = {PROBE_PHASE + 1, N_PHASES};
+#else
+    const int nl = N_LAUNCHES; int plo[N_PHASES], phi[N_PHASES];
+    for (int li = 0; li < N_LAUNCHES; ++li) { plo[li] = (N_LAUNCHES == 1) ? 0 : li; phi[li] = (N_LAUNCHES == 1) ? N_PHASES : li + 1; }
+#endif
+    for (int li = 0; li < nl; ++li) {
+        a.ph_lo = plo[li]; a.ph_hi = phi[li]; a.li = li; a.pad = 0;
         hipLaunchKernelGGL(mk_fwd, dim3(256), dim3(NWAVES * 64), LDS_BYTES, stream, a);
         const hipError_t le = hipPeekAtLastError();
         if (le != hipSuccess) { fprintf(stderr, "kernel_launch: launch %d failed: %s\n", li, hipGetErrorName(le)); break; }
```

Result: faster. 609.4 us (-7.8%).
